# Performance work log

Hardware: AMD Instinct MI355X
Metric: run time of the kernel (lower is better)

## Reference

```python
"""One inference step (DEPTH layers) of a hybrid decoder trunk: parallel Mamba-2 SSD mixer and
multi-scale causal pooling mixer, merged by per-channel sigmoid gates (Griffin style), inside a
macaron pair of half-step SwiGLU FFNs, with Gemma-3n style gated per-layer input embeddings.

Inputs:
  x_prompt   (BATCH, SEQ, D_MODEL)            new sequences, positions 0..SEQ-1
  x_sample   (DEC_BATCH, DEC_SEQ, D_MODEL)    new tokens at positions PAST_LEN..PAST_LEN+DEC_SEQ-1
  state_ssm  (DEPTH, DEC_BATCH, N_HEADS, HEAD_DIM, D_STATE)  SSD recurrent state after PAST_LEN tokens
  state_conv (DEPTH, DEC_BATCH, CONV_W-1, CONV_DIM)          last CONV_W-1 pre-conv x/B/C rows
  state_pool (DEPTH, DEC_BATCH, POOL_BUF, POOL_DIM)          last POOL_BUF pooling-input rows
  p_prompt   (DEPTH, BATCH, SEQ, PLE_DIM), p_sample (DEPTH, DEC_BATCH, DEC_SEQ, PLE_DIM)
  followed by the layer weights (leading DEPTH axis) and the final norm gain.

Output tuple:
  (y_prompt    (BATCH, SEQ, D_MODEL),
   y_sample    (DEC_BATCH, DEC_SEQ, D_MODEL),
   ssm_prompt  (DEPTH, BATCH, N_HEADS, HEAD_DIM, D_STATE),
   conv_prompt (DEPTH, BATCH, CONV_W-1, CONV_DIM),
   pool_prompt (DEPTH, BATCH, POOL_BUF, POOL_DIM),
   ssm_sample  (DEPTH, DEC_BATCH, N_HEADS, HEAD_DIM, D_STATE),
   conv_sample (DEPTH, DEC_BATCH, CONV_W-1, CONV_DIM),
   pool_sample (DEPTH, DEC_BATCH, POOL_BUF, POOL_DIM))
"""
import math
import jax, jax.numpy as jnp
from jax import lax
import numpy as np

D_MODEL = 1024
BATCH = 8
SEQ = 2048
DEPTH = 1
DEC_BATCH = 128
DEC_SEQ = 8
PAST_LEN = 16384

D_INNER = 2 * D_MODEL
HEAD_DIM = 64
N_HEADS = D_INNER // HEAD_DIM
N_GROUPS = 8
HEADS_PER_GROUP = N_HEADS // N_GROUPS
D_STATE = 128
CONV_W = 4
CONV_DIM = D_INNER + 2 * N_GROUPS * D_STATE
CHUNK = 128
POOL_DIM = D_MODEL
POOL_WINDOWS = (2, 4, 8, 16)
N_POOL_GROUPS = len(POOL_WINDOWS)
POOL_GC = POOL_DIM // N_POOL_GROUPS
POOL_BUF = max(POOL_WINDOWS) - 1
N_BRANCH = 2
IN_DIM = D_INNER + CONV_DIM + N_HEADS + POOL_DIM + N_BRANCH * D_MODEL
D_FF = 2816
PLE_DIM = 256
EPS = 1e-6


def _rmsnorm(x, g):
    xf = x.astype(jnp.float32)
    y = xf * lax.rsqrt(jnp.mean(xf * xf, axis=-1, keepdims=True) + EPS)
    return (y * g.astype(jnp.float32)).astype(x.dtype)


def _swiglu(u, w_gu, w_down):
    gate, up = jnp.split(u @ w_gu, 2, axis=-1)
    return (jax.nn.silu(gate) * up) @ w_down


def _ssd(x, dt, A, Bm, Cm, h0):
    b, l = x.shape[:2]
    q = min(CHUNK, l)
    nc = -(-l // q)
    pad = nc * q - l
    if pad:
        padw = lambda a: jnp.pad(a, [(0, 0), (0, pad)] + [(0, 0)] * (a.ndim - 2))
        x, dt, Bm, Cm = padw(x), padw(dt), padw(Bm), padw(Cm)
    rs = lambda a: a.reshape((b, nc, q) + a.shape[2:])
    x, dt, Bm, Cm = rs(x), rs(dt), rs(Bm), rs(Cm)
    a_cs = jnp.cumsum(dt * A, axis=2)
    causal = jnp.tril(jnp.ones((q, q), dtype=bool))
    diff = a_cs[:, :, :, None] - a_cs[:, :, None, :]
    decay = jnp.exp(jnp.where(causal[:, :, None, None], diff, -jnp.inf))
    cb = jnp.einsum('bcqgn,bcsgn->bcqsg', Cm, Bm).astype(jnp.float32)
    w_in = cb[..., None] * decay * dt[:, :, None]
    y_diag = jnp.einsum('bcqsgr,bcsgrp->bcqgrp', w_in, x)
    decay_s = jnp.exp(a_cs[:, :, -1:] - a_cs)
    xw = (decay_s * dt)[..., None] * x
    st = jnp.einsum('bcsgn,bcsgrp->bcgrpn', Bm, xw).astype(jnp.float32)
    chunk_decay = jnp.exp(a_cs[:, :, -1])

    def step(h, inp):
        d, s = inp
        return d[..., None, None] * h + s, h

    h_last, h_prev = lax.scan(step, h0.astype(jnp.float32),
                              (jnp.moveaxis(chunk_decay, 1, 0), jnp.moveaxis(st, 1, 0)))
    y_off = jnp.einsum('bcqgn,cbgrpn->bcqgrp', Cm, h_prev) * jnp.exp(a_cs)[..., None]
    y = (y_diag + y_off).reshape((b, nc * q) + x.shape[3:])[:, :l]
    return y, h_last


def _pool(v, prev, pos0):
    l = v.shape[1]
    ext = jnp.concatenate([prev.astype(v.dtype), v], axis=1)
    cs = jnp.cumsum(ext.astype(jnp.float32), axis=1)
    cs = jnp.pad(cs, [(0, 0), (1, 0), (0, 0)])
    t = jnp.arange(l)
    outs = []
    for gi, w in enumerate(POOL_WINDOWS):
        sl = slice(gi * POOL_GC, (gi + 1) * POOL_GC)
        s = cs[:, POOL_BUF + 1:POOL_BUF + 1 + l, sl] - cs[:, POOL_BUF + 1 - w:POOL_BUF + 1 - w + l, sl]
        cnt = jnp.minimum(pos0 + t + 1, w).astype(jnp.float32)
        outs.append(s / cnt[None, :, None])
    mean = jnp.concatenate(outs, axis=-1)
    return (mean - v.astype(jnp.float32)).astype(v.dtype), ext[:, -POOL_BUF:]


def _layer(x, p, ssm0, conv0, pool0, pos0,
           norm_ffn1, w_ffn1_gu, w_ffn1_down, norm_mix, w_in, conv_w, conv_b,
           dt_bias, a_log, d_skip, norm_ssd, w_ssd_out, w_pool_group, pool_scale,
           w_pool_out, w_o, norm_ffn2, w_ffn2_gu, w_ffn2_down, norm_ple, w_ple_gate, w_ple):
    b, l, _ = x.shape
    h = x + 0.5 * _swiglu(_rmsnorm(x, norm_ffn1), w_ffn1_gu, w_ffn1_down)
    u = _rmsnorm(h, norm_mix)
    proj = u @ w_in
    cuts = np.cumsum([D_INNER, CONV_DIM, N_HEADS, POOL_DIM]).tolist()
    z, xbc, dt_raw, v, gates = jnp.split(proj, cuts, axis=-1)
    ext = jnp.concatenate([conv0.astype(xbc.dtype), xbc], axis=1)
    conv = conv_b + sum(ext[:, k:k + l] * conv_w[k] for k in range(CONV_W))
    new_conv = ext[:, -(CONV_W - 1):]
    xbc = jax.nn.silu(conv)
    xs, Bm, Cm = jnp.split(xbc, [D_INNER, D_INNER + N_GROUPS * D_STATE], axis=-1)
    xs = xs.reshape(b, l, N_GROUPS, HEADS_PER_GROUP, HEAD_DIM)
    Bm = Bm.reshape(b, l, N_GROUPS, D_STATE)
    Cm = Cm.reshape(b, l, N_GROUPS, D_STATE)
    dt = jax.nn.softplus(dt_raw.astype(jnp.float32) + dt_bias.astype(jnp.float32))
    dt = dt.reshape(b, l, N_GROUPS, HEADS_PER_GROUP)
    A = -jnp.exp(a_log.astype(jnp.float32)).reshape(N_GROUPS, HEADS_PER_GROUP)
    h0 = ssm0.reshape(b, N_GROUPS, HEADS_PER_GROUP, HEAD_DIM, D_STATE)
    y, h_last = _ssd(xs, dt, A, Bm, Cm, h0)
    y = y + d_skip.reshape(N_GROUPS, HEADS_PER_GROUP)[..., None] * xs
    y = y.reshape(b, l, D_INNER).astype(x.dtype) * jax.nn.silu(z)
    y = _rmsnorm(y.reshape(b, l, N_GROUPS, D_INNER // N_GROUPS),
                 norm_ssd.reshape(N_GROUPS, D_INNER // N_GROUPS)).reshape(b, l, D_INNER)
    a_branch = y @ w_ssd_out
    pooled, new_pool = _pool(v, pool0, pos0)
    pooled = jnp.einsum('blgc,gcd->blgd', pooled.reshape(b, l, N_POOL_GROUPS, POOL_GC), w_pool_group)
    b_branch = (pooled.reshape(b, l, POOL_DIM) * pool_scale) @ w_pool_out
    g = jax.nn.sigmoid(gates.astype(jnp.float32)).reshape(b, l, N_BRANCH, D_MODEL).astype(x.dtype)
    h = h + (g[:, :, 0] * a_branch + g[:, :, 1] * b_branch) @ w_o
    h = h + 0.5 * _swiglu(_rmsnorm(h, norm_ffn2), w_ffn2_gu, w_ffn2_down)
    pg = jax.nn.sigmoid((_rmsnorm(h, norm_ple) @ w_ple_gate).astype(jnp.float32)).astype(x.dtype)
    h = h + pg * (p @ w_ple)
    new_ssm = h_last.reshape(b, N_HEADS, HEAD_DIM, D_STATE).astype(ssm0.dtype)
    return h, new_ssm, new_conv, new_pool


def setup_inputs(seed: int = 0) -> dict:
    key = jax.random.key(seed)
    ks = iter(jax.random.split(key, 48))
    f32 = jnp.float32
    nrm = lambda shape, s: jax.random.normal(next(ks), shape, f32) * s
    gain = lambda shape: 1.0 + nrm(shape, 0.02)
    d = {}
    d['x_prompt'] = nrm((BATCH, SEQ, D_MODEL), 1.0)
    d['x_sample'] = nrm((DEC_BATCH, DEC_SEQ, D_MODEL), 1.0)
    d['state_ssm'] = nrm((DEPTH, DEC_BATCH, N_HEADS, HEAD_DIM, D_STATE), 0.1)
    d['state_conv'] = nrm((DEPTH, DEC_BATCH, CONV_W - 1, CONV_DIM), 1.0)
    d['state_pool'] = nrm((DEPTH, DEC_BATCH, POOL_BUF, POOL_DIM), 1.0)
    d['p_prompt'] = nrm((DEPTH, BATCH, SEQ, PLE_DIM), 1.0)
    d['p_sample'] = nrm((DEPTH, DEC_BATCH, DEC_SEQ, PLE_DIM), 1.0)
    d['norm_ffn1'] = gain((DEPTH, D_MODEL))
    d['w_ffn1_gu'] = nrm((DEPTH, D_MODEL, 2 * D_FF), D_MODEL ** -0.5)
    d['w_ffn1_down'] = nrm((DEPTH, D_FF, D_MODEL), D_FF ** -0.5)
    d['norm_mix'] = gain((DEPTH, D_MODEL))
    d['w_in'] = nrm((DEPTH, D_MODEL, IN_DIM), D_MODEL ** -0.5)
    d['conv_w'] = nrm((DEPTH, CONV_W, CONV_DIM), CONV_W ** -0.5)
    d['conv_b'] = nrm((DEPTH, CONV_DIM), 0.01)
    dt0 = jnp.exp(jax.random.uniform(next(ks), (DEPTH, N_HEADS), f32,
                                     minval=math.log(1e-3), maxval=math.log(1e-1)))
    d['dt_bias'] = dt0 + jnp.log(-jnp.expm1(-dt0))
    d['a_log'] = jnp.log(jax.random.uniform(next(ks), (DEPTH, N_HEADS), f32, minval=1.0, maxval=16.0))
    d['d_skip'] = gain((DEPTH, N_HEADS))
    d['norm_ssd'] = gain((DEPTH, D_INNER))
    d['w_ssd_out'] = nrm((DEPTH, D_INNER, D_MODEL), D_INNER ** -0.5)
    d['w_pool_group'] = nrm((DEPTH, N_POOL_GROUPS, POOL_GC, POOL_GC), POOL_GC ** -0.5)
    d['pool_scale'] = gain((DEPTH, POOL_DIM))
    d['w_pool_out'] = nrm((DEPTH, POOL_DIM, D_MODEL), POOL_DIM ** -0.5)
    d['w_o'] = nrm((DEPTH, D_MODEL, D_MODEL), D_MODEL ** -0.5)
    d['norm_ffn2'] = gain((DEPTH, D_MODEL))
    d['w_ffn2_gu'] = nrm((DEPTH, D_MODEL, 2 * D_FF), D_MODEL ** -0.5)
    d['w_ffn2_down'] = nrm((DEPTH, D_FF, D_MODEL), D_FF ** -0.5)
    d['norm_ple'] = gain((DEPTH, D_MODEL))
    d['w_ple_gate'] = nrm((DEPTH, D_MODEL, D_MODEL), D_MODEL ** -0.5)
    d['w_ple'] = nrm((DEPTH, PLE_DIM, D_MODEL), PLE_DIM ** -0.5)
    d['norm_final'] = gain((D_MODEL,))
    return d


def reference(x_prompt, x_sample, state_ssm, state_conv, state_pool, p_prompt, p_sample,
              norm_ffn1, w_ffn1_gu, w_ffn1_down, norm_mix, w_in, conv_w, conv_b,
              dt_bias, a_log, d_skip, norm_ssd, w_ssd_out, w_pool_group, pool_scale,
              w_pool_out, w_o, norm_ffn2, w_ffn2_gu, w_ffn2_down, norm_ple, w_ple_gate,
              w_ple, norm_final):
    hp, hs = x_prompt, x_sample
    ssm_p, conv_p, pool_p, ssm_s, conv_s, pool_s = [], [], [], [], [], []
    for i in range(DEPTH):
        w = (norm_ffn1[i], w_ffn1_gu[i], w_ffn1_down[i], norm_mix[i], w_in[i], conv_w[i], conv_b[i],
             dt_bias[i], a_log[i], d_skip[i], norm_ssd[i], w_ssd_out[i], w_pool_group[i],
             pool_scale[i], w_pool_out[i], w_o[i], norm_ffn2[i], w_ffn2_gu[i], w_ffn2_down[i],
             norm_ple[i], w_ple_gate[i], w_ple[i])
        z_ssm = jnp.zeros((BATCH, N_HEADS, HEAD_DIM, D_STATE), state_ssm.dtype)
        z_conv = jnp.zeros((BATCH, CONV_W - 1, CONV_DIM), hp.dtype)
        z_pool = jnp.zeros((BATCH, POOL_BUF, POOL_DIM), hp.dtype)
        hp, s1, c1, q1 = _layer(hp, p_prompt[i], z_ssm, z_conv, z_pool, 0, *w)
        hs, s2, c2, q2 = _layer(hs, p_sample[i], state_ssm[i], state_conv[i], state_pool[i], PAST_LEN, *w)
        ssm_p.append(s1); conv_p.append(c1); pool_p.append(q1)
        ssm_s.append(s2); conv_s.append(c2); pool_s.append(q2)
    y_prompt = _rmsnorm(hp, norm_final)
    y_sample = _rmsnorm(hs, norm_final)
    return (y_prompt, y_sample, jnp.stack(ssm_p), jnp.stack(conv_p), jnp.stack(pool_p),
            jnp.stack(ssm_s), jnp.stack(conv_s), jnp.stack(pool_s))
```

## Files before the change

kernel.hip:

```cpp
#include <hip/hip_runtime.h>
#include <cstdio>
#include <cstdint>

#define REP_MASK 0x0
#ifndef MK_MULTI_LAUNCH
#define MK_MULTI_LAUNCH 0
#endif

#define GAS __attribute__((address_space(1)))
#define LAS __attribute__((address_space(3)))
typedef unsigned short bf16_t;
typedef short bf16x8 __attribute__((ext_vector_type(8)));
typedef float f32x4 __attribute__((ext_vector_type(4)));
typedef float f32x2 __attribute__((ext_vector_type(2)));
typedef unsigned u32x4 __attribute__((ext_vector_type(4)));
typedef unsigned u32x2 __attribute__((ext_vector_type(2)));
typedef GAS unsigned gu32;

constexpr int DM = 1024, BATCH = 8, SEQ = 2048, DECB = 128, DECS = 8;
constexpr int MP = BATCH * SEQ, MS = DECB * DECS, M = MP + MS;
constexpr int DI = 2048, HD = 64, NH = 32, NG = 8, HPG = 4, DSTATE = 128, CD = 4096;
constexpr int PD = 1024, PBUF = 15, DFF = 2816, PLE = 256;
constexpr int IN_DIM = 9248, NIN = 9472;
constexpr float EPS = 1e-6f;
constexpr int NWAVES = 8, NTHREADS = 512;

constexpr size_t MiB = 1u << 20;
constexpr size_t WS_CTL = 0, CTL_ZERO_BYTES = 1 * MiB;
constexpr size_t WS_STATS_A = 2 * MiB, WS_STATS_B = 4 * MiB, WS_DT = 6 * MiB, WS_CDEC = 9 * MiB;
constexpr size_t WS_WGU1 = 10 * MiB, WS_WD1 = 21 * MiB, WS_WIN = 27 * MiB, WS_WSSO = 46 * MiB, WS_W2 = 50 * MiB, WS_WO = 52 * MiB,
                 WS_WGU2 = 54 * MiB, WS_WD2 = 65 * MiB, WS_WPG = 71 * MiB, WS_WPLE = 73 * MiB, WS_PB = 74 * MiB, WS_WPOT = 480 * MiB, WS_WGRP = 483 * MiB;
constexpr size_t WS_Z = 84 * MiB, WS_XBC = 152 * MiB, WS_V = 288 * MiB, WS_GATES = 322 * MiB, WS_HB = 390 * MiB, WS_HPREV = 424 * MiB, WS_HALO = 488 * MiB, WS_END = 492 * MiB;
constexpr size_t WS_ACT = WS_XBC, WS_T1 = WS_XBC, WS_MERGED = WS_V, WS_Q = WS_GATES, WS_XB = WS_HB, WS_POOLED = WS_HB;
static_assert(WS_STATS_A + (size_t)M * 16 * 4 <= WS_STATS_B && WS_STATS_B + (size_t)M * 16 * 4 <= WS_DT && WS_DT + (size_t)M * 32 * 4 <= WS_WGU1, "ws map (small)");
static_assert(WS_WGU1 + (size_t)2 * DFF * DM * 2 <= WS_WD1 && WS_WD1 + (size_t)DM * DFF * 2 <= WS_WIN && WS_WIN + (size_t)NIN * DM * 2 <= WS_WSSO && WS_WSSO + (size_t)DM * DI * 2 <= WS_W2, "ws map (w1)");
static_assert(WS_WGU2 + (size_t)2 * DFF * DM * 2 <= WS_WD2 && WS_WD2 + (size_t)DM * DFF * 2 <= WS_WPG && WS_WPLE + (size_t)DM * PLE * 2 <= WS_PB && WS_PB + (size_t)M * PLE * 2 <= WS_Z, "ws map (w2)");
static_assert(WS_Z + (size_t)M * DI * 2 <= WS_XBC && WS_XBC + (size_t)M * CD * 2 <= WS_V && WS_V + (size_t)M * PD * 2 <= WS_GATES && WS_GATES + (size_t)M * 2 * DM * 2 <= WS_HB &&
              WS_HB + (size_t)M * DM * 2 <= WS_HPREV && WS_HPREV + (size_t)BATCH * 16 * NH * HD * DSTATE * 2 <= WS_END, "ws map (act)");
static_assert(WS_ACT + (size_t)M * DFF * 2 <= WS_V && WS_T1 + (size_t)M * DM * 4 <= WS_V, "ws overlays");
constexpr int CW_BAR = 4096;

constexpr size_t O_Y = 0, O_SSM_P = (size_t)M * DM, O_CONV_P = O_SSM_P + (size_t)BATCH * NH * HD * DSTATE, O_POOL_P = O_CONV_P + (size_t)BATCH * 3 * CD,
                 O_SSM_S = O_POOL_P + (size_t)BATCH * PBUF * PD, O_CONV_S = O_SSM_S + (size_t)DECB * NH * HD * DSTATE, O_POOL_S = O_CONV_S + (size_t)DECB * 3 * CD,
                 O_END = O_POOL_S + (size_t)DECB * PBUF * PD;

constexpr int RING_BYTES = 131072, LDSCTL_OFF = RING_BYTES, MISC_OFF = LDSCTL_OFF + 320, LDS_BYTES = 147456;

#define RLX_AGENT __ATOMIC_RELAXED, __HIP_MEMORY_SCOPE_AGENT
#define LDS_WAIT() asm volatile("s_waitcnt lgkmcnt(0)" ::: "memory")
#define VM_WAIT() asm volatile("s_waitcnt vmcnt(0)" ::: "memory")

__device__ __forceinline__ unsigned f2bf(float f) { unsigned u = __builtin_bit_cast(unsigned, f); return (u + 0x7fffu + ((u >> 16) & 1u)) >> 16; }
__device__ __forceinline__ unsigned cvt_pk_bf16(float lo, float hi);
__device__ __forceinline__ unsigned pk2(float lo, float hi) { return cvt_pk_bf16(lo, hi); }
__device__ __forceinline__ float bf2f(unsigned b) { return __builtin_bit_cast(float, b << 16); }
__device__ __forceinline__ float bflo(unsigned w) { return __builtin_bit_cast(float, w << 16); }
__device__ __forceinline__ float bfhi(unsigned w) { return __builtin_bit_cast(float, w & 0xffff0000u); }
typedef __bf16 bf16x2_t __attribute__((ext_vector_type(2)));
__device__ __forceinline__ unsigned cvt_pk_bf16(float lo, float hi) { const bf16x2_t v = {(__bf16)lo, (__bf16)hi}; return __builtin_bit_cast(unsigned, v); }
__device__ __forceinline__ float sigm_f(float x) { return __builtin_amdgcn_rcpf(1.0f + __expf(-x)); }
__device__ __forceinline__ float silu_f(float x) { return x * __builtin_amdgcn_rcpf(1.0f + __expf(-x)); }
__device__ __forceinline__ float wave_sum(float v) {
#pragma unroll
    for (int o = 1; o < 64; o <<= 1) v += __shfl_xor(v, o);
    return v;
}

struct Frame {
    LAS unsigned char* lds;
    volatile LAS unsigned* MISC;
    gu32* ctl;
    int tid, lane, wave, vcu, G;
    unsigned char* ws;
    float* out;
    const float* in[30];
};
enum { I_XP = 0, I_XS, I_SSM, I_CONV, I_POOL, I_PP, I_PS, I_NFFN1, I_WGU1, I_WD1, I_NMIX, I_WIN, I_CONVW, I_CONVB, I_DTB, I_ALOG, I_DSKIP, I_NSSD, I_WSSO, I_WPGRP, I_PSCALE,
       I_WPOUT, I_WO, I_NFFN2, I_WGU2, I_WD2, I_NPLE, I_WPG, I_WPLE, I_NFINAL };

namespace pg8 {
constexpr int BM = 256, BK = 64, HALF = 128, HTB = HALF * BK * 2, STAGE_BYTES = 8 * HTB, NXCD = 8, WGM = 8;
__host__ __device__ __forceinline__ int lds_byte(int r, int c) { const int st = (r >> 4) * 2 + (c >> 5), rr = r & 15, cc = c & 31, ob = rr * 64 + cc * 2; return st * 1024 + (ob ^ (((ob >> 9) & 1) << 5)); }
__host__ __device__ __forceinline__ void stage_rc(int b, int& R, int& C) { const int st = b / 1024, sb = b % 1024, swz = sb ^ (((sb >> 9) & 1) << 5); R = (st >> 1) * 16 + swz / 64; C = (st & 1) * 32 + (swz % 64) / 2; }
__host__ __device__ __forceinline__ int perm32(int rho) { const int n = rho >> 4, i = rho & 15; return 8 * (i >> 2) + 4 * n + (i & 3); }
struct Unit { int pm, pn; };
struct Gemm { const bf16_t* A; const bf16_t* Bt; int M, N, K; int lda; int a_pn_step; };
struct StaticOrder {
    int nM, nN, nwg, G, c;
    __host__ __device__ void init(int M_, int N_, int G_, int c_) { nM = M_ / BM; nN = N_ / BM; nwg = nM * nN; G = G_; c = c_; }
    __host__ __device__ void init_tail(int M_, int N_, int G_, int c_) { init(M_, N_, G_, (G_ - 1) - c_); }
    __host__ __device__ bool next(int i, Unit& u) const {
        const long L = (long)i * G + c; if (L >= nwg) return false;
        int wgid = (int)L; { const int q = nwg / NXCD, r = nwg % NXCD, xcd = wgid % NXCD, off = wgid / NXCD; wgid = (xcd < r ? xcd * (q + 1) : r * (q + 1) + (xcd - r) * q) + off; }
        const int nig = WGM * nN, gid = wgid / nig, fm = gid * WGM, gsz = (nM - fm) < WGM ? (nM - fm) : WGM;
        u.pm = fm + ((wgid % nig) % gsz); u.pn = (wgid % nig) / gsz; return true;
    }
};

enum EpiKind { EK_GU = 1, EK_RES = 2, EK_WIN = 3, EK_T1 = 4, EK_MERGE = 5, EK_BF16 = 6, EK_PLE = 7 };
struct Epi {
    const float* stats_in;
    float* stats_out;
    bf16_t* obf;
    float* of32;
    const float* res_p; const float* res_s;
    const bf16_t* gates;
    const bf16_t* q;
    bf16_t *Z, *XBC, *V, *GATES, *HALO; float* DT; const float* dt_bias; float *conv_p, *conv_s, *pool_p, *pool_s;
    int kind; int ldo; float coef; int pad;
};

__device__ __forceinline__ u32x4 pack8(const f32x4 a, const f32x4 b) { u32x4 w; w.x = cvt_pk_bf16(a[0], a[1]); w.y = cvt_pk_bf16(a[2], a[3]); w.z = cvt_pk_bf16(b[0], b[1]); w.w = cvt_pk_bf16(b[2], b[3]); return w; }
__device__ __forceinline__ void unpack8(const u32x4 w, f32x4& a, f32x4& b) { a = (f32x4){bflo(w.x), bfhi(w.x), bflo(w.y), bfhi(w.y)}; b = (f32x4){bflo(w.z), bfhi(w.z), bflo(w.w), bfhi(w.w)}; }

__device__ __forceinline__ float row_rs(const float* stats, int row) {
    if (!stats) return 1.0f;
    const GAS f32x4* sp = (const GAS f32x4*)(stats + (size_t)row * 16);
    const f32x4 a = sp[0], b = sp[1], c = sp[2], d = sp[3]; const f32x4 s = (a + b) + (c + d);
    return __builtin_amdgcn_rsqf(((s[0] + s[1]) + (s[2] + s[3])) * (1.0f / 1024.0f) + EPS);
}
__device__ __forceinline__ float softplus_f(float x) { const float e = __expf(-fabsf(x)); const float l = (e < 0.01f) ? e * (1.0f - e * (0.5f - e * (1.0f / 3.0f))) : __logf(1.0f + e); return fmaxf(x, 0.f) + l; }

__device__ __forceinline__ void epilogue(const Epi& E, const f32x4 (&acc)[2][2][4][2], const Unit& u, int wr, int wc, int fr, int fq) {
    const int rowb = u.pm * BM + wr * 64 + fr;
    const int cin = wc * 32 + 8 * fq;
    if (E.kind == EK_GU) {
#pragma unroll
        for (int ai = 0; ai < 2; ++ai)
#pragma unroll
            for (int m = 0; m < 4; ++m) { const int row = rowb + ai * HALF + m * 16; const float r = row_rs(E.stats_in, row);
                const f32x4 g0 = acc[ai][0][m][0] * r, u0 = acc[ai][1][m][0] * r, g1 = acc[ai][0][m][1] * r, u1 = acc[ai][1][m][1] * r;
                const f32x4 o0 = (f32x4){silu_f(g0[0]) * u0[0], silu_f(g0[1]) * u0[1], silu_f(g0[2]) * u0[2], silu_f(g0[3]) * u0[3]};
                const f32x4 o1 = (f32x4){silu_f(g1[0]) * u1[0], silu_f(g1[1]) * u1[1], silu_f(g1[2]) * u1[2], silu_f(g1[3]) * u1[3]};
                *(GAS u32x4*)(E.obf + (size_t)row * E.ldo + u.pn * HALF + cin) = pack8(o0, o1); }
    } else if (E.kind == EK_RES) {
#pragma unroll
        for (int ai = 0; ai < 2; ++ai)
#pragma unroll
            for (int m = 0; m < 4; ++m) { const int row = rowb + ai * HALF + m * 16;
                const float* rp = (row < MP) ? E.res_p + (size_t)row * DM : E.res_s + (size_t)(row - MP) * DM;
                float ss = 0.f;
#pragma unroll
                for (int bj = 0; bj < 2; ++bj) { const int col = u.pn * BM + bj * HALF + cin;
                    const f32x4 r0 = *(const GAS f32x4*)(rp + col), r1 = *(const GAS f32x4*)(rp + col + 4);
                    const f32x4 h0 = r0 + acc[ai][bj][m][0] * E.coef, h1 = r1 + acc[ai][bj][m][1] * E.coef;
                    *(GAS f32x4*)(E.of32 + (size_t)row * DM + col) = h0; *(GAS f32x4*)(E.of32 + (size_t)row * DM + col + 4) = h1;
                    *(GAS u32x4*)(E.obf + (size_t)row * DM + col) = pack8(h0, h1);
                    ss += (h0[0] * h0[0] + h0[1] * h0[1]) + (h0[2] * h0[2] + h0[3] * h0[3]) + (h1[0] * h1[0] + h1[1] * h1[1]) + (h1[2] * h1[2] + h1[3] * h1[3]); }
                ss += __shfl_xor(ss, 16); ss += __shfl_xor(ss, 32);
                if (fq == 0) *(GAS float*)(E.stats_out + (size_t)row * 16 + u.pn * 4 + wc) = ss; }
    } else if (E.kind == EK_WIN) {
        const int pn = u.pn;
        if (pn < 8) {
            const int colt = pn * BM + cin;
#pragma unroll
            for (int ai = 0; ai < 2; ++ai)
#pragma unroll
                for (int m = 0; m < 4; ++m) { const int row = rowb + ai * HALF + m * 16; const float r = row_rs(E.stats_in, row);
#pragma unroll
                    for (int bj = 0; bj < 2; ++bj) { f32x4 v0 = acc[ai][bj][m][0] * r, v1 = acc[ai][bj][m][1] * r;
#pragma unroll
                        for (int j = 0; j < 4; ++j) { v0[j] = silu_f(v0[j]); v1[j] = silu_f(v1[j]); }
                        *(GAS u32x4*)(E.Z + (size_t)row * DI + colt + bj * HALF) = pack8(v0, v1); } }
        } else if (pn >= 28 && pn < 36) {
            const int colt = (pn - 28) * BM + cin;
#pragma unroll
            for (int ai = 0; ai < 2; ++ai)
#pragma unroll
                for (int m = 0; m < 4; ++m) { const int row = rowb + ai * HALF + m * 16; const float r = row_rs(E.stats_in, row);
#pragma unroll
                    for (int bj = 0; bj < 2; ++bj) { f32x4 v0 = acc[ai][bj][m][0] * r, v1 = acc[ai][bj][m][1] * r;
#pragma unroll
                        for (int j = 0; j < 4; ++j) { v0[j] = sigm_f(v0[j]); v1[j] = sigm_f(v1[j]); }
                        *(GAS u32x4*)(E.GATES + (size_t)row * (2 * DM) + colt + bj * HALF) = pack8(v0, v1); } }
        } else if (pn < 28) {
            const bool isx = pn < 24; bf16_t* const O = isx ? E.XBC : E.V; const int ldo = isx ? CD : PD; const int colt = (isx ? pn - 8 : pn - 24) * BM + cin;
            const int keep = isx ? 3 : PBUF;
#pragma unroll
            for (int ai = 0; ai < 2; ++ai)
#pragma unroll
                for (int m = 0; m < 4; ++m) { const int row = rowb + ai * HALF + m * 16; const float r = row_rs(E.stats_in, row);
                    float* sp = nullptr;
                    if (row < MP) { const int sb = row >> 11, st = row & (SEQ - 1); if (st >= SEQ - keep) sp = (isx ? E.conv_p : E.pool_p) + ((size_t)sb * keep + (st - (SEQ - keep))) * ldo + colt; }
                    else { const int sb = (row - MP) >> 3, st = (row - MP) & 7; const int si = st - (DECS - keep); if (si >= 0) sp = (isx ? E.conv_s : E.pool_s) + ((size_t)sb * keep + si) * ldo + colt; }
                    bf16_t* hp = nullptr;
                    if (isx && row < MP) { const int st = row & (SEQ - 1), tm = st & 127; if (tm >= 125 && st < SEQ - 3) hp = E.HALO + ((((size_t)(row >> 11) * 16 + (st >> 7) + 1) * 3 + (tm - 125)) * CD) + colt; }
#pragma unroll
                    for (int bj = 0; bj < 2; ++bj) { const f32x4 v0 = acc[ai][bj][m][0] * r, v1 = acc[ai][bj][m][1] * r;
                        const u32x4 pk = pack8(v0, v1);
                        *(GAS u32x4*)(O + (size_t)row * ldo + colt + bj * HALF) = pk;
                        if (hp) *(GAS u32x4*)(hp + bj * HALF) = pk;
                        if (sp) { *(GAS f32x4*)(sp + bj * HALF) = v0; *(GAS f32x4*)(sp + bj * HALF + 4) = v1; } } }
        } else if (wc == 0) {
            const f32x4 b0 = *(const GAS f32x4*)(E.dt_bias + 8 * fq), b1 = *(const GAS f32x4*)(E.dt_bias + 8 * fq + 4);
#pragma unroll
            for (int ai = 0; ai < 2; ++ai)
#pragma unroll
                for (int m = 0; m < 4; ++m) { const int row = rowb + ai * HALF + m * 16; const float r = row_rs(E.stats_in, row);
                    f32x4 v0 = acc[ai][0][m][0] * r + b0, v1 = acc[ai][0][m][1] * r + b1;
#pragma unroll
                    for (int j = 0; j < 4; ++j) { v0[j] = softplus_f(v0[j]); v1[j] = softplus_f(v1[j]); }
                    *(GAS f32x4*)(E.DT + (size_t)row * 32 + 8 * fq) = v0; *(GAS f32x4*)(E.DT + (size_t)row * 32 + 8 * fq + 4) = v1; }
        }
    } else if (E.kind == EK_T1) {
#pragma unroll
        for (int ai = 0; ai < 2; ++ai)
#pragma unroll
            for (int m = 0; m < 4; ++m) { const int row = rowb + ai * HALF + m * 16;
#pragma unroll
                for (int bj = 0; bj < 2; ++bj) { const int col = u.pn * BM + bj * HALF + cin;
                    f32x4 g0, g1; unpack8(*(const GAS u32x4*)(E.gates + (size_t)row * (2 * DM) + col), g0, g1);
                    *(GAS f32x4*)(E.of32 + (size_t)row * DM + col) = g0 * acc[ai][bj][m][0]; *(GAS f32x4*)(E.of32 + (size_t)row * DM + col + 4) = g1 * acc[ai][bj][m][1]; } }
    } else if (E.kind == EK_MERGE) {
#pragma unroll
        for (int ai = 0; ai < 2; ++ai)
#pragma unroll
            for (int m = 0; m < 4; ++m) { const int row = rowb + ai * HALF + m * 16;
#pragma unroll
                for (int bj = 0; bj < 2; ++bj) { const int col = u.pn * BM + bj * HALF + cin;
                    f32x4 g0, g1; unpack8(*(const GAS u32x4*)(E.gates + (size_t)row * (2 * DM) + DM + col), g0, g1);
                    const f32x4 t0 = *(const GAS f32x4*)(E.res_p + (size_t)row * DM + col), t1 = *(const GAS f32x4*)(E.res_p + (size_t)row * DM + col + 4);
                    *(GAS u32x4*)(E.obf + (size_t)row * DM + col) = pack8(t0 + g0 * acc[ai][bj][m][0], t1 + g1 * acc[ai][bj][m][1]); } }
    } else if (E.kind == EK_BF16) {
#pragma unroll
        for (int ai = 0; ai < 2; ++ai)
#pragma unroll
            for (int m = 0; m < 4; ++m) { const int row = rowb + ai * HALF + m * 16;
#pragma unroll
                for (int bj = 0; bj < 2; ++bj) { const int col = u.pn * BM + bj * HALF + cin;
                    *(GAS u32x4*)(E.obf + (size_t)row * E.ldo + col) = pack8(acc[ai][bj][m][0], acc[ai][bj][m][1]); } }
    } else if (E.kind == EK_PLE) {
#pragma unroll
        for (int ai = 0; ai < 2; ++ai)
#pragma unroll
            for (int m = 0; m < 4; ++m) { const int row = rowb + ai * HALF + m * 16; const float r = row_rs(E.stats_in, row);
                float ss = 0.f;
#pragma unroll
                for (int bj = 0; bj < 2; ++bj) { const int col = u.pn * BM + bj * HALF + cin;
                    f32x4 q0, q1; unpack8(*(const GAS u32x4*)(E.q + (size_t)row * DM + col), q0, q1);
                    const f32x4 r0 = *(const GAS f32x4*)(E.of32 + (size_t)row * DM + col), r1 = *(const GAS f32x4*)(E.of32 + (size_t)row * DM + col + 4);
                    f32x4 h0, h1;
#pragma unroll
                    for (int j = 0; j < 4; ++j) { h0[j] = r0[j] + sigm_f(acc[ai][bj][m][0][j] * r) * q0[j]; h1[j] = r1[j] + sigm_f(acc[ai][bj][m][1][j] * r) * q1[j]; }
                    *(GAS f32x4*)(E.of32 + (size_t)row * DM + col) = h0; *(GAS f32x4*)(E.of32 + (size_t)row * DM + col + 4) = h1;
                    ss += (h0[0] * h0[0] + h0[1] * h0[1]) + (h0[2] * h0[2] + h0[3] * h0[3]) + (h1[0] * h1[0] + h1[1] * h1[1]) + (h1[2] * h1[2] + h1[3] * h1[3]); }
                ss += __shfl_xor(ss, 16); ss += __shfl_xor(ss, 32);
                if (fq == 0) *(GAS float*)(E.stats_out + (size_t)row * 16 + u.pn * 4 + wc) = ss; }
    }
}


__device__ __forceinline__ void epi_seg(const Epi& E, int row, int col, f32x4 v0, f32x4 v1, int lane) {
    if (E.kind == EK_RES) {
        const float* rp = ((row < MP) ? E.res_p + (size_t)row * DM : E.res_s + (size_t)(row - MP) * DM) + col;
        const f32x4 h0 = *(const GAS f32x4*)rp + v0 * E.coef, h1 = *(const GAS f32x4*)(rp + 4) + v1 * E.coef;
        *(GAS f32x4*)(E.of32 + (size_t)row * DM + col) = h0; *(GAS f32x4*)(E.of32 + (size_t)row * DM + col + 4) = h1;
        *(GAS u32x4*)(E.obf + (size_t)row * DM + col) = pack8(h0, h1);
        float ss = (h0[0] * h0[0] + h0[1] * h0[1]) + (h0[2] * h0[2] + h0[3] * h0[3]) + (h1[0] * h1[0] + h1[1] * h1[1]) + (h1[2] * h1[2] + h1[3] * h1[3]);
        ss += __shfl_xor(ss, 1); ss += __shfl_xor(ss, 2); ss += __shfl_xor(ss, 4);
        if ((lane & 7) == 0) *(GAS float*)(E.stats_out + (size_t)row * 16 + (col >> 6)) = ss;
    } else if (E.kind == EK_T1) {
        f32x4 g0, g1; unpack8(*(const GAS u32x4*)(E.gates + (size_t)row * (2 * DM) + col), g0, g1);
        *(GAS f32x4*)(E.of32 + (size_t)row * DM + col) = g0 * v0; *(GAS f32x4*)(E.of32 + (size_t)row * DM + col + 4) = g1 * v1;
    } else if (E.kind == EK_MERGE) {
        f32x4 g0, g1; unpack8(*(const GAS u32x4*)(E.gates + (size_t)row * (2 * DM) + DM + col), g0, g1);
        const f32x4 t0 = *(const GAS f32x4*)(E.res_p + (size_t)row * DM + col), t1 = *(const GAS f32x4*)(E.res_p + (size_t)row * DM + col + 4);
        *(GAS u32x4*)(E.obf + (size_t)row * DM + col) = pack8(t0 + g0 * v0, t1 + g1 * v1);
    } else if (E.kind == EK_BF16) {
        *(GAS u32x4*)(E.obf + (size_t)row * E.ldo + col) = pack8(v0, v1);
    } else if (E.kind == EK_PLE) {
        const float r = row_rs(E.stats_in, row);
        f32x4 q0, q1; unpack8(*(const GAS u32x4*)(E.q + (size_t)row * DM + col), q0, q1);
        const f32x4 r0 = *(const GAS f32x4*)(E.of32 + (size_t)row * DM + col), r1 = *(const GAS f32x4*)(E.of32 + (size_t)row * DM + col + 4);
        f32x4 h0, h1;
#pragma unroll
        for (int j = 0; j < 4; ++j) { h0[j] = r0[j] + sigm_f(v0[j] * r) * q0[j]; h1[j] = r1[j] + sigm_f(v1[j] * r) * q1[j]; }
        *(GAS f32x4*)(E.of32 + (size_t)row * DM + col) = h0; *(GAS f32x4*)(E.of32 + (size_t)row * DM + col + 4) = h1;
        float ss = (h0[0] * h0[0] + h0[1] * h0[1]) + (h0[2] * h0[2] + h0[3] * h0[3]) + (h1[0] * h1[0] + h1[1] * h1[1]) + (h1[2] * h1[2] + h1[3] * h1[3]);
        ss += __shfl_xor(ss, 1); ss += __shfl_xor(ss, 2); ss += __shfl_xor(ss, 4);
        if ((lane & 7) == 0) *(GAS float*)(E.stats_out + (size_t)row * 16 + (col >> 6)) = ss;
    }
}
__device__ __forceinline__ void gemm_small(LAS unsigned char* lds, const Gemm g, const Epi& E, int row_base, int nrows, int G, int c) {
    const int tid = threadIdx.x, wid = __builtin_amdgcn_readfirstlane(tid >> 6), lane = tid & 63, ql = lane & 15, gq = lane >> 4;
    const int K = g.K, nkt = K / 64, ntn = g.N / 64, ntiles = (nrows / 64) * ntn;
    for (int v = c; v < ntiles; v += G) {
        const int r0 = row_base + 64 * (v / ntn), c0 = 64 * (v % ntn);
        f32x4 acc[4][4];
#pragma unroll
        for (int m = 0; m < 4; ++m)
#pragma unroll
            for (int n = 0; n < 4; ++n) acc[m][n] = (f32x4){0.f, 0.f, 0.f, 0.f};
        const bf16_t* const ap = g.A + (size_t)(r0 + ql) * g.lda + 8 * gq;
        const bf16_t* const bp = g.Bt + (size_t)(c0 + ql) * K + 8 * gq;
        bf16x8 af[4][2], bf[4][2];
        if (wid < nkt) {
#pragma unroll
            for (int m = 0; m < 4; ++m)
#pragma unroll
                for (int ks = 0; ks < 2; ++ks) { af[m][ks] = *(const GAS bf16x8*)(ap + (size_t)(16 * m) * g.lda + 64 * wid + 32 * ks); bf[m][ks] = *(const GAS bf16x8*)(bp + (size_t)(16 * m) * K + 64 * wid + 32 * ks); }
        }
        for (int kt = wid; kt < nkt; kt += 8) {
            bf16x8 an[4][2], bn[4][2];
            const int kn = (kt + 8 < nkt) ? kt + 8 : kt;
#pragma unroll
            for (int m = 0; m < 4; ++m)
#pragma unroll
                for (int ks = 0; ks < 2; ++ks) { an[m][ks] = *(const GAS bf16x8*)(ap + (size_t)(16 * m) * g.lda + 64 * kn + 32 * ks); bn[m][ks] = *(const GAS bf16x8*)(bp + (size_t)(16 * m) * K + 64 * kn + 32 * ks); }
#pragma unroll
            for (int ks = 0; ks < 2; ++ks)
#pragma unroll
                for (int m = 0; m < 4; ++m)
#pragma unroll
                    for (int n = 0; n < 4; ++n) acc[m][n] = __builtin_amdgcn_mfma_f32_16x16x32_bf16(bf[n][ks], af[m][ks], acc[m][n], 0, 0, 0);
#pragma unroll
            for (int m = 0; m < 4; ++m)
#pragma unroll
                for (int ks = 0; ks < 2; ++ks) { af[m][ks] = an[m][ks]; bf[m][ks] = bn[m][ks]; }
        }
        LAS f32x4* const slab = (LAS f32x4*)(lds + wid * 16384);
#pragma unroll
        for (int m = 0; m < 4; ++m)
#pragma unroll
            for (int n = 0; n < 4; ++n) slab[(16 * m + ql) * 16 + ((4 * n + gq) ^ ql)] = acc[m][n];
        __syncthreads();
        const int rr = 8 * wid + (lane >> 3), ch0 = 2 * (lane & 7);
        f32x4 v0 = (f32x4){0.f, 0.f, 0.f, 0.f}, v1 = v0;
#pragma unroll
        for (int s8 = 0; s8 < 8; ++s8) { const LAS f32x4* sl = (const LAS f32x4*)(lds + s8 * 16384) + rr * 16; v0 += sl[ch0 ^ (rr & 15)]; v1 += sl[(ch0 + 1) ^ (rr & 15)]; }
        epi_seg(E, r0 + rr, c0 + 8 * (lane & 7), v0, v1, lane);
        __syncthreads();
    }
}

__device__ __forceinline__ void gemm_phase(LAS unsigned char* lds, const Gemm g, const StaticOrder& S, const Epi& E) {
    const int tid = threadIdx.x, wid = __builtin_amdgcn_readfirstlane(tid >> 6), lane = tid & 63, wr = wid >> 2, wc = wid & 3, fr = lane & 15, fq = lane >> 4;
    const int K = g.K, nt = K / BK;
    unsigned voffA[2], voffB[2];
#pragma unroll
    for (int i = 0; i < 2; ++i) { int R, C; stage_rc(tid * 16 + i * 8192, R, C); const int Rb = (R & ~31) + perm32(R & 31);
        voffA[i] = (unsigned)(R * g.lda + C) * 2u; voffB[i] = (unsigned)(Rb * K + C) * 2u; }
    const size_t kstep = (size_t)(BK * 2);
    const size_t hstep = (size_t)HALF * K * 2, hstepA = (size_t)HALF * g.lda * 2;
    const size_t tstep = 2 * hstep, tstepA = 2 * hstepA, pnstepA = (size_t)g.a_pn_step * 2;
    const unsigned ldsw = (unsigned)wid * 1024u;
    const int aoff = lds_byte(wr * 64 + fr, fq * 8), boff = lds_byte(wc * 32 + fr, fq * 8);
#define PG8_SA(b, h) (((b) * 2 + (h)) * HTB)
#define PG8_SB(b, h) ((4 + (b) * 2 + (h)) * HTB)
#define PG8_STAGE(bufoff, gbase, voff) do { _Pragma("unroll") for (int _i = 0; _i < 2; ++_i) \
        __builtin_amdgcn_global_load_lds((const unsigned*)((const char*)(gbase) + (voff)[_i]), (LAS unsigned*)(lds + (bufoff) + ldsw + _i * 8192), 16, 0, 0); } while (0)
#define PG8_LDA(dst, b, h) do { _Pragma("unroll") for (int m = 0; m < 4; ++m) _Pragma("unroll") for (int k = 0; k < 2; ++k) dst[m][k] = *(const LAS bf16x8*)(lds + PG8_SA(b, h) + aoff + m * 2048 + k * 1024); } while (0)
#define PG8_LDB(dst, b, h) do { _Pragma("unroll") for (int n = 0; n < 2; ++n) _Pragma("unroll") for (int k = 0; k < 2; ++k) dst[n][k] = *(const LAS bf16x8*)(lds + PG8_SB(b, h) + boff + n * 2048 + k * 1024); } while (0)
#define PG8_MMA(ai, bj, At, Bt) do { __builtin_amdgcn_s_setprio(1); _Pragma("unroll") for (int m = 0; m < 4; ++m) _Pragma("unroll") for (int n = 0; n < 2; ++n) _Pragma("unroll") for (int k = 0; k < 2; ++k) \
        acc[ai][bj][m][n] = __builtin_amdgcn_mfma_f32_16x16x32_bf16(Bt[n][k], At[m][k], acc[ai][bj][m][n], 0, 0, 0); __builtin_amdgcn_s_setprio(0); } while (0)
#define PG8_WAIT_V(n) asm volatile("s_waitcnt vmcnt(" #n ")" ::: "memory")
#define PG8_WAIT_L(n) asm volatile("s_waitcnt lgkmcnt(" #n ")" ::: "memory")
#define PG8_BAR __builtin_amdgcn_s_barrier()
#define PG8_SCHED __builtin_amdgcn_sched_barrier(0)
    Unit cur, nxt; int ui = 0;
    if (!S.next(0, cur)) return;
    f32x4 acc[2][2][4][2];
#pragma unroll
    for (int a = 0; a < 2; ++a)
#pragma unroll
        for (int b = 0; b < 2; ++b)
#pragma unroll
            for (int m = 0; m < 4; ++m)
#pragma unroll
                for (int n = 0; n < 2; ++n) acc[a][b][m][n] = (f32x4){0.f, 0.f, 0.f, 0.f};
    bf16x8 At[4][2], B0[2][2], B1[2][2];
    const char* cA = (const char*)g.A + (size_t)cur.pm * tstepA + (size_t)cur.pn * pnstepA; const char* cB = (const char*)g.Bt + (size_t)cur.pn * tstep;
    PG8_STAGE(PG8_SB(0, 0), cB, voffB); PG8_STAGE(PG8_SB(0, 1), cB + hstep, voffB); PG8_STAGE(PG8_SA(0, 0), cA, voffA); PG8_STAGE(PG8_SA(0, 1), cA + hstepA, voffA);
    if (wr == 1) PG8_BAR;
    PG8_WAIT_V(2); PG8_BAR;
    PG8_STAGE(PG8_SB(1, 0), cB + kstep, voffB); PG8_STAGE(PG8_SA(1, 0), cA + kstep, voffA); PG8_STAGE(PG8_SB(1, 1), cB + hstep + kstep, voffB);
    PG8_WAIT_V(6); PG8_BAR;
    for (;;) {
        const bool has_next = S.next(ui + 1, nxt);
        const char* nA = has_next ? (const char*)g.A + (size_t)nxt.pm * tstepA + (size_t)nxt.pn * pnstepA : cA; const char* nB = has_next ? (const char*)g.Bt + (size_t)nxt.pn * tstep : cB;
        for (int t = 0; t < nt; t += 2) {
            const bool last = (t == nt - 2);
            const char* a1 = cA + (size_t)(t + 1) * kstep;
            const char* a2 = last ? nA : cA + (size_t)(t + 2) * kstep; const char* b2 = last ? nB : cB + (size_t)(t + 2) * kstep;
            const char* a3 = a2 + kstep; const char* b3 = b2 + kstep;
            PG8_LDB(B0, 0, 0); PG8_LDB(B1, 0, 1); PG8_SCHED; PG8_LDA(At, 0, 0); PG8_STAGE(PG8_SA(1, 1), a1 + hstepA, voffA);
            PG8_WAIT_V(8); PG8_WAIT_L(0); PG8_BAR; PG8_MMA(0, 0, At, B0); PG8_MMA(0, 1, At, B1); PG8_BAR; PG8_SCHED;
            PG8_LDA(At, 0, 1); PG8_STAGE(PG8_SB(0, 0), b2, voffB); PG8_STAGE(PG8_SB(0, 1), b2 + hstep, voffB); PG8_STAGE(PG8_SA(0, 0), a2, voffA);
            PG8_WAIT_V(8); PG8_WAIT_L(0); PG8_BAR; PG8_MMA(1, 0, At, B0); PG8_MMA(1, 1, At, B1); PG8_BAR; PG8_SCHED;
            PG8_LDB(B0, 1, 0); PG8_LDB(B1, 1, 1); PG8_SCHED; PG8_LDA(At, 1, 0); PG8_STAGE(PG8_SA(0, 1), a2 + hstepA, voffA);
            PG8_WAIT_V(8); PG8_WAIT_L(0); PG8_BAR; PG8_MMA(0, 0, At, B0); PG8_MMA(0, 1, At, B1); PG8_BAR; PG8_SCHED;
            PG8_LDA(At, 1, 1); PG8_STAGE(PG8_SB(1, 0), b3, voffB); PG8_STAGE(PG8_SB(1, 1), b3 + hstep, voffB); PG8_STAGE(PG8_SA(1, 0), a3, voffA);
            PG8_WAIT_V(8); PG8_WAIT_L(0); PG8_BAR; PG8_MMA(1, 0, At, B0); PG8_MMA(1, 1, At, B1); PG8_BAR; PG8_SCHED;
        }
        if (wr == 0) PG8_BAR;
        epilogue(E, acc, cur, wr, wc, fr, fq);
        if (!has_next) break;
#pragma unroll
        for (int a = 0; a < 2; ++a)
#pragma unroll
            for (int b = 0; b < 2; ++b)
#pragma unroll
                for (int m = 0; m < 4; ++m)
#pragma unroll
                    for (int n = 0; n < 2; ++n) acc[a][b][m][n] = (f32x4){0.f, 0.f, 0.f, 0.f};
        cur = nxt; cA = nA; cB = nB; ++ui;
        if (wr == 1) PG8_BAR;
    }
    PG8_WAIT_V(0);
    PG8_BAR;
#undef PG8_SA
#undef PG8_SB
#undef PG8_STAGE
#undef PG8_LDA
#undef PG8_LDB
#undef PG8_MMA
#undef PG8_WAIT_V
#undef PG8_WAIT_L
#undef PG8_BAR
#undef PG8_SCHED
}
}

#define XB_TMO      128
#define XB_XCNT(j)  (256  + 64 * (j))
#define XB_XSUB(j)  (1280 + 64 * (j))
#define XB_XGEN(j)  (2304 + 64 * (j))
#define XB_TOP      3328
#define XB_TOPGEN   3392
#define XCD_BAR_WORDS 3456
#define XB_SPIN_CAP (1u << 18)
__device__ __forceinline__ unsigned xb_ld(unsigned* p)              { return __hip_atomic_load(p, __ATOMIC_RELAXED, __HIP_MEMORY_SCOPE_AGENT); }
__device__ __forceinline__ unsigned xb_add(unsigned* p, unsigned v) { return __hip_atomic_fetch_add(p, v, __ATOMIC_RELAXED, __HIP_MEMORY_SCOPE_AGENT); }
__device__ __forceinline__ unsigned xb_xcc_id() { return (unsigned)__builtin_amdgcn_s_getreg((3 << 11) | 20) & 0xFu; }
#define XB_SPIN(cond, bar) do { unsigned _sp = 0; while (cond) { __builtin_amdgcn_s_sleep(1); \
    if ((++_sp & 255u) == 0u) { if (xb_ld(&(bar)[XB_TMO])) break; if (_sp > XB_SPIN_CAP) { atomicAdd(&(bar)[XB_TMO], 1u); break; } } } } while (0)
struct XcdBarrier { unsigned* bar; unsigned x; volatile LAS unsigned* st; };
__device__ __forceinline__ XcdBarrier xcd_barrier_post(unsigned* bar, volatile LAS unsigned* st) {
    XcdBarrier b; b.bar = bar; b.x = xb_xcc_id(); b.st = st;
    if (threadIdx.x == 0) (void)xb_add(&bar[XB_XCNT(b.x)], 1u);
    return b;
}
__device__ __forceinline__ void xcd_barrier_complete(unsigned* bar, unsigned x, unsigned& nloc, unsigned& nx) {
    const unsigned G = gridDim.x * gridDim.y * gridDim.z;
    unsigned sum, cnt, mine, sp = 0u;
    for (;;) {
        sum = 0u; cnt = 0u; mine = 0u;
#pragma unroll
        for (unsigned j = 0; j < 16; ++j) { const unsigned c = xb_ld(&bar[XB_XCNT(j)]); sum += c; cnt += (c > 0u) ? 1u : 0u; mine = (j == x) ? c : mine; }
        if (sum == G) break;
        __builtin_amdgcn_s_sleep(1);
        if ((++sp & 255u) == 0u) { if (xb_ld(&bar[XB_TMO])) break; if (sp > XB_SPIN_CAP) { atomicAdd(&bar[XB_TMO], 1u); break; } }
    }
    nloc = mine > 0u ? mine : 1u; nx = cnt > 0u ? cnt : 1u;
}
__device__ __forceinline__ void xcd_barrier(const XcdBarrier& b) {
    asm volatile("s_waitcnt vmcnt(0)" ::: "memory");
    __syncthreads();
    if (threadIdx.x == 0) {
        unsigned* bar = b.bar;
        __builtin_amdgcn_s_waitcnt(0);
        unsigned nloc = b.st[0], nx = b.st[1];
        if (nloc == 0u) { xcd_barrier_complete(bar, b.x, nloc, nx); b.st[0] = nloc; b.st[1] = nx; }
        const unsigned old = xb_add(&bar[XB_XSUB(b.x)], 1u);
        const unsigned gen = old / nloc;
        if (old + 1u == (gen + 1u) * nloc) {
            __builtin_amdgcn_fence(__ATOMIC_RELEASE, "agent");
            asm volatile("s_waitcnt vmcnt(0)" ::: "memory");
            const unsigned og = xb_add(&bar[XB_TOP], 1u);
            const unsigned tg = og / nx;
            if (og + 1u == (tg + 1u) * nx) xb_add(&bar[XB_TOPGEN], 1u);
            else XB_SPIN(xb_ld(&bar[XB_TOPGEN]) == tg, bar);
            __builtin_amdgcn_fence(__ATOMIC_ACQUIRE, "agent");
            xb_add(&bar[XB_XGEN(b.x)], 1u);
            asm volatile("s_waitcnt vmcnt(0)" ::: "memory");
        } else {
            XB_SPIN(xb_ld(&bar[XB_XGEN(b.x)]) == gen, bar);
            __builtin_amdgcn_fence(__ATOMIC_ACQUIRE, "agent");
            asm volatile("s_waitcnt vmcnt(0)" ::: "memory");
        }
    }
    __syncthreads();
}

__device__ __forceinline__ void p0_transpose_item(const float* W, int K, int N, const float* gain, bf16_t* WT, int k0, int n0, int drow0, LAS float* scr, int lane) {
#pragma unroll
    for (int i = 0; i < 8; ++i) { const int kk = 8 * i + (lane >> 3), nn = 4 * (lane & 7);
        f32x4 v = *(const GAS f32x4*)(W + (size_t)(k0 + kk) * N + n0 + nn);
        if (gain) v = v * *(const GAS float*)(gain + k0 + kk);
        scr[kk * 33 + nn] = v.x; scr[kk * 33 + nn + 1] = v.y; scr[kk * 33 + nn + 2] = v.z; scr[kk * 33 + nn + 3] = v.w; }
    LDS_WAIT(); asm volatile("" ::: "memory");
    const int c = lane & 7;
#pragma unroll
    for (int j = 0; j < 4; ++j) { const int n = (lane >> 3) + 8 * j; const LAS float* s = scr + (8 * c) * 33 + n;
        u32x4 o; o.x = pk2(s[0 * 33], s[1 * 33]); o.y = pk2(s[2 * 33], s[3 * 33]); o.z = pk2(s[4 * 33], s[5 * 33]); o.w = pk2(s[6 * 33], s[7 * 33]);
        *(GAS u32x4*)(WT + (size_t)(drow0 + n) * K + k0 + 8 * c) = o; }
    LDS_WAIT(); asm volatile("" ::: "memory");
}
__device__ __forceinline__ int map_gu(int n0) { return n0 < DFF ? (n0 / 128) * 256 + (n0 % 128) : ((n0 - DFF) / 128) * 256 + 128 + ((n0 - DFF) % 128); }
__device__ __forceinline__ int map_win(int n0) { return n0 < 6144 ? n0 : (n0 < 6176 ? 9216 + (n0 - 6144) : n0 - 32); }

__device__ __forceinline__ void p0_prologue(Frame& F) {
    LAS float* scr = (LAS float*)(F.lds + F.wave * 16384);
    const int gw = F.vcu * NWAVES + F.wave, NGW = F.G * NWAVES, lane = F.lane;
    bf16_t* const wgu1 = (bf16_t*)(F.ws + WS_WGU1); bf16_t* const wd1 = (bf16_t*)(F.ws + WS_WD1); bf16_t* const win = (bf16_t*)(F.ws + WS_WIN);
    bf16_t* const wsso = (bf16_t*)(F.ws + WS_WSSO); bf16_t* const wo = (bf16_t*)(F.ws + WS_WO); bf16_t* const wgu2 = (bf16_t*)(F.ws + WS_WGU2);
    bf16_t* const wd2 = (bf16_t*)(F.ws + WS_WD2); bf16_t* const wpg = (bf16_t*)(F.ws + WS_WPG); bf16_t* const wple = (bf16_t*)(F.ws + WS_WPLE);
    constexpr int I_GU = (DM / 64) * (2 * DFF / 32), I_D = (DFF / 64) * (DM / 32), I_IN = (DM / 64) * (IN_DIM / 32), I_SSO = (DI / 64) * (DM / 32), I_SQ = (DM / 64) * (DM / 32), I_PLE = (PLE / 64) * (DM / 32);
    constexpr int NITEMS = 2 * I_GU + 2 * I_D + I_IN + I_SSO + 3 * I_SQ + I_PLE;
    bf16_t* const wpot = (bf16_t*)(F.ws + WS_WPOT);
    for (int it = gw; it < NITEMS; it += NGW) {
        int r = it;
        if (r < I_GU) { const int nb = 2 * DFF / 32, kb = r / nb, n0 = (r % nb) * 32; p0_transpose_item(F.in[I_WGU1], DM, 2 * DFF, F.in[I_NFFN1], wgu1, kb * 64, n0, map_gu(n0), scr, lane); continue; } r -= I_GU;
        if (r < I_GU) { const int nb = 2 * DFF / 32, kb = r / nb, n0 = (r % nb) * 32; p0_transpose_item(F.in[I_WGU2], DM, 2 * DFF, F.in[I_NFFN2], wgu2, kb * 64, n0, map_gu(n0), scr, lane); continue; } r -= I_GU;
        if (r < I_D) { const int nb = DM / 32, kb = r / nb, n0 = (r % nb) * 32; p0_transpose_item(F.in[I_WD1], DFF, DM, nullptr, wd1, kb * 64, n0, n0, scr, lane); continue; } r -= I_D;
        if (r < I_D) { const int nb = DM / 32, kb = r / nb, n0 = (r % nb) * 32; p0_transpose_item(F.in[I_WD2], DFF, DM, nullptr, wd2, kb * 64, n0, n0, scr, lane); continue; } r -= I_D;
        if (r < I_IN) { const int nb = IN_DIM / 32, kb = r / nb, n0 = (r % nb) * 32; p0_transpose_item(F.in[I_WIN], DM, IN_DIM, F.in[I_NMIX], win, kb * 64, n0, map_win(n0), scr, lane); continue; } r -= I_IN;
        if (r < I_SSO) { const int nb = DM / 32, kb = r / nb, n0 = (r % nb) * 32; p0_transpose_item(F.in[I_WSSO], DI, DM, F.in[I_NSSD], wsso, kb * 64, n0, n0, scr, lane); continue; } r -= I_SSO;
        if (r < I_SQ) { const int nb = DM / 32, kb = r / nb, n0 = (r % nb) * 32; p0_transpose_item(F.in[I_WO], DM, DM, nullptr, wo, kb * 64, n0, n0, scr, lane); continue; } r -= I_SQ;
        if (r < I_SQ) { const int nb = DM / 32, kb = r / nb, n0 = (r % nb) * 32; p0_transpose_item(F.in[I_WPG], DM, DM, F.in[I_NPLE], wpg, kb * 64, n0, n0, scr, lane); continue; } r -= I_SQ;
        if (r < I_SQ) { const int nb = DM / 32, kb = r / nb, n0 = (r % nb) * 32; p0_transpose_item(F.in[I_WPOUT], PD, DM, F.in[I_PSCALE], wpot, kb * 64, n0, n0, scr, lane); continue; } r -= I_SQ;
        { const int nb = DM / 32, kb = r / nb, n0 = (r % nb) * 32; p0_transpose_item(F.in[I_WPLE], PLE, DM, nullptr, wple, kb * 64, n0, n0, scr, lane); }
    }
    {
        bf16_t* const wgrp = (bf16_t*)(F.ws + WS_WGRP); const float* Wg = F.in[I_WPGRP];
        for (int e = F.vcu * NTHREADS + F.tid; e < 4 * 256 * 256 / 8; e += F.G * NTHREADS) {
            const f32x4 a = *(const GAS f32x4*)(Wg + (size_t)e * 8), b = *(const GAS f32x4*)(Wg + (size_t)e * 8 + 4);
            u32x4 o; o.x = pk2(a.x, a.y); o.y = pk2(a.z, a.w); o.z = pk2(b.x, b.y); o.w = pk2(b.z, b.w);
            *(GAS u32x4*)(wgrp + (size_t)e * 8) = o; }
    }
    {
        bf16_t* const XB = (bf16_t*)(F.ws + WS_XB); bf16_t* const PB = (bf16_t*)(F.ws + WS_PB); float* const stA = (float*)(F.ws + WS_STATS_A);
        for (int m = gw; m < M; m += NGW) {
            const float* xrow = (m < MP) ? F.in[I_XP] + (size_t)m * DM : F.in[I_XS] + (size_t)(m - MP) * DM;
            const GAS f32x4* xr = (const GAS f32x4*)xrow + lane;
            f32x4 v[4]; float s = 0.f;
#pragma unroll
            for (int j = 0; j < 4; ++j) { v[j] = xr[64 * j]; s += (v[j].x * v[j].x + v[j].y * v[j].y) + (v[j].z * v[j].z + v[j].w * v[j].w); }
            s = wave_sum(s);
            GAS u32x2* o8 = (GAS u32x2*)(XB + (size_t)m * DM) + lane;
#pragma unroll
            for (int j = 0; j < 4; ++j) { u32x2 w; w.x = pk2(v[j].x, v[j].y); w.y = pk2(v[j].z, v[j].w); o8[64 * j] = w; }
            if (lane < 16) *(GAS float*)(stA + (size_t)m * 16 + lane) = (lane == 0) ? s : 0.f;
            const float* prow = (m < MP) ? F.in[I_PP] + (size_t)m * PLE : F.in[I_PS] + (size_t)(m - MP) * PLE;
            const f32x4 pv = *((const GAS f32x4*)prow + lane);
            u32x2 w; w.x = pk2(pv.x, pv.y); w.y = pk2(pv.z, pv.w); *((GAS u32x2*)(PB + (size_t)m * PLE) + lane) = w;
        }
    }
}


typedef short v4i16_t __attribute__((ext_vector_type(4)));
constexpr int IMG_B = 0, IMG_C = 32768, IMG_X = 65536, TAB_ACS = RING_BYTES + 1024, TAB_DT = TAB_ACS + 2048, TAB_SD = TAB_DT + 2048;
constexpr int NCHUNK = SEQ / 128;
template <bool XS> __device__ __forceinline__ int img_off(int row, int ch) { return XS ? 256 * row + 16 * (ch ^ ((row & 7) << 1)) : 256 * row + 16 * (ch ^ (((row & 3) << 2) | ((row >> 2) & 3))); }
__device__ __forceinline__ bf16x8 tr_pair(const LAS unsigned char* p0, const LAS unsigned char* p1) {
    const v4i16_t a = __builtin_amdgcn_ds_read_tr16_b64_v4i16((LAS v4i16_t*)p0), b = __builtin_amdgcn_ds_read_tr16_b64_v4i16((LAS v4i16_t*)p1);
    return (bf16x8){a[0], a[1], a[2], a[3], b[0], b[1], b[2], b[3]};
}
__device__ __forceinline__ void ssd_tables(Frame& F, size_t row0, int g) {
    LAS float* const acs = (LAS float*)(F.lds + TAB_ACS); LAS float* const dtl = (LAS float*)(F.lds + TAB_DT); LAS float* const sdec = (LAS float*)(F.lds + TAB_SD);
    const float* const DT = (const float*)(F.ws + WS_DT);
    if (F.wave < 4) {
        const int r = F.wave, lane = F.lane, head = g * HPG + r;
        const float Ah = -__expf(*(const GAS float*)(F.in[I_ALOG] + head));
        const float d0 = *(const GAS float*)(DT + (row0 + 2 * lane) * 32 + head), d1 = *(const GAS float*)(DT + (row0 + 2 * lane + 1) * 32 + head);
        const float a0 = d0 * Ah, a1 = d1 * Ah, loc = a0 + a1;
        float inc = loc;
#pragma unroll
        for (int o = 1; o < 64; o <<= 1) { const float t = __shfl_up(inc, o); if (lane >= o) inc += t; }
        const float exc = inc - loc;
        acs[(2 * lane) * 4 + r] = exc + a0; acs[(2 * lane + 1) * 4 + r] = inc;
        dtl[(2 * lane) * 4 + r] = d0; dtl[(2 * lane + 1) * 4 + r] = d1;
    }
    __syncthreads();
    { const int s = F.tid >> 2, r = F.tid & 3; sdec[s * 4 + r] = __expf(acs[127 * 4 + r] - acs[s * 4 + r]) * dtl[s * 4 + r]; }
    __syncthreads();
}
__device__ __forceinline__ void ssd_fill_conv(Frame& F, size_t row0, int b, int c, int g) {
    const int t = F.tid;
    int kind, cc, run;
    if (t < 256) { kind = 0; cc = t & 31; run = t >> 5; } else if (t < 384) { kind = 1; cc = (t - 256) & 15; run = (t - 256) >> 4; } else { kind = 2; cc = (t - 384) & 15; run = (t - 384) >> 4; }
    const int gch = (kind == 0 ? g * 256 : (kind == 1 ? DI + g * DSTATE : DI + NG * DSTATE + g * DSTATE)) + 8 * cc;
    bf16_t* const XBC = (bf16_t*)(F.ws + WS_XBC); const bf16_t* const HALO = (const bf16_t*)(F.ws + WS_HALO);
    const float* const convw = F.in[I_CONVW]; const float* const convb = F.in[I_CONVB];
    u32x4 raw[19];
#pragma unroll
    for (int i = 0; i < 19; ++i) {
        if (i < 3 && run == 0) { if (c == 0) raw[i] = (u32x4){0u, 0u, 0u, 0u}; else raw[i] = *(const GAS u32x4*)(HALO + ((((size_t)b * 16 + c) * 3 + i) * CD) + gch); }
        else raw[i] = *(const GAS u32x4*)(XBC + (row0 + 16 * run + i - 3) * CD + gch); }
    float cw[4][8], cb[8];
#pragma unroll
    for (int k = 0; k < 4; ++k) { const f32x4 a = *(const GAS f32x4*)(convw + (size_t)k * CD + gch), b_ = *(const GAS f32x4*)(convw + (size_t)k * CD + gch + 4);
        cw[k][0] = a.x; cw[k][1] = a.y; cw[k][2] = a.z; cw[k][3] = a.w; cw[k][4] = b_.x; cw[k][5] = b_.y; cw[k][6] = b_.z; cw[k][7] = b_.w; }
    { const f32x4 a = *(const GAS f32x4*)(convb + gch), b_ = *(const GAS f32x4*)(convb + gch + 4); cb[0] = a.x; cb[1] = a.y; cb[2] = a.z; cb[3] = a.w; cb[4] = b_.x; cb[5] = b_.y; cb[6] = b_.z; cb[7] = b_.w; }
    asm volatile("s_waitcnt vmcnt(0)" ::: "memory");
    __syncthreads();
    LAS unsigned char* const img = F.lds + (kind == 0 ? IMG_X + (cc >> 4) * 32768 : IMG_B);
    const LAS float* const sdec = (const LAS float*)(F.lds + TAB_SD);
    const int chl = cc & 15, hr = cc >> 3;
#pragma unroll
    for (int i = 0; i < 16; ++i) {
        const int s = 16 * run + i;
        float o[8];
#pragma unroll
        for (int j2 = 0; j2 < 4; ++j2) {
            const unsigned w0 = raw[i][j2], w1 = raw[i + 1][j2], w2 = raw[i + 2][j2], w3 = raw[i + 3][j2];
            const float lo = cb[2 * j2] + cw[0][2 * j2] * bflo(w0) + cw[1][2 * j2] * bflo(w1) + cw[2][2 * j2] * bflo(w2) + cw[3][2 * j2] * bflo(w3);
            const float hi = cb[2 * j2 + 1] + cw[0][2 * j2 + 1] * bfhi(w0) + cw[1][2 * j2 + 1] * bfhi(w1) + cw[2][2 * j2 + 1] * bfhi(w2) + cw[3][2 * j2 + 1] * bfhi(w3);
            o[2 * j2] = silu_f(lo); o[2 * j2 + 1] = silu_f(hi);
        }
        u32x4 pk; pk.x = cvt_pk_bf16(o[0], o[1]); pk.y = cvt_pk_bf16(o[2], o[3]); pk.z = cvt_pk_bf16(o[4], o[5]); pk.w = cvt_pk_bf16(o[6], o[7]);
        *(GAS u32x4*)(XBC + (row0 + s) * CD + gch) = pk;
        if (kind == 0) { const float sc = sdec[s * 4 + hr];
            pk.x = cvt_pk_bf16(o[0] * sc, o[1] * sc); pk.y = cvt_pk_bf16(o[2] * sc, o[3] * sc); pk.z = cvt_pk_bf16(o[4] * sc, o[5] * sc); pk.w = cvt_pk_bf16(o[6] * sc, o[7] * sc); }
        if (kind != 2) *(LAS u32x4*)(img + img_off<false>(s, chl)) = pk;
    }
}
__device__ __forceinline__ void ssd_fill_copy(Frame& F, size_t row0, int g) {
    const int t = F.tid;
    int kind, cc, run;
    if (t < 256) { kind = 0; cc = t & 31; run = t >> 5; } else if (t < 384) { kind = 1; cc = (t - 256) & 15; run = (t - 256) >> 4; } else { kind = 2; cc = (t - 384) & 15; run = (t - 384) >> 4; }
    const int gch = (kind == 0 ? g * 256 : (kind == 1 ? DI + g * DSTATE : DI + NG * DSTATE + g * DSTATE)) + 8 * cc;
    const bf16_t* const XBC = (const bf16_t*)(F.ws + WS_XBC);
    u32x4 raw[16];
#pragma unroll
    for (int i = 0; i < 16; ++i) raw[i] = *(const GAS u32x4*)(XBC + (row0 + 16 * run + i) * CD + gch);
    LAS unsigned char* const img = F.lds + (kind == 0 ? IMG_X + (cc >> 4) * 32768 : (kind == 1 ? IMG_B : IMG_C));
    const int chl = cc & 15;
#pragma unroll
    for (int i = 0; i < 16; ++i) { const int s = 16 * run + i; *(LAS u32x4*)(img + (kind == 0 ? img_off<true>(s, chl) : img_off<false>(s, chl))) = raw[i]; }
}
__device__ __forceinline__ void ssd_states_phase(Frame& F) {
    bf16_t* const ST = (bf16_t*)(F.ws + WS_HPREV);
    float* const CDEC = (float*)(F.ws + WS_CDEC);
    const int w = F.wave, lane = F.lane, ql = lane & 15, gq = lane >> 4, qq = ql >> 2, pp = ql & 3, r = w >> 1, nh = w & 1;
    for (int it = F.vcu; it < BATCH * NCHUNK * NG; it += F.G) {
        const int g = it & 7, c = (it >> 3) & (NCHUNK - 1), b = it >> 7;
        const size_t row0 = (size_t)b * SEQ + (size_t)c * 128;
        ssd_tables(F, row0, g);
        ssd_fill_conv(F, row0, b, c, g);
        __syncthreads();
        f32x4 acc[4][4];
#pragma unroll
        for (int i = 0; i < 4; ++i)
#pragma unroll
            for (int j = 0; j < 4; ++j) acc[i][j] = (f32x4){0.f, 0.f, 0.f, 0.f};
        const LAS unsigned char* const bimg = F.lds + IMG_B; const LAS unsigned char* const ximg = F.lds + IMG_X + (r >> 1) * 32768;
#pragma unroll
        for (int ks = 0; ks < 4; ++ks) {
            bf16x8 af[4], xf[4];
            const int rw0 = 32 * ks + 8 * gq + qq;
#pragma unroll
            for (int nf = 0; nf < 4; ++nf) { const int col = 64 * nh + 16 * nf + 4 * pp;
                af[nf] = tr_pair(bimg + img_off<false>(rw0, col >> 3) + 2 * (col & 7), bimg + img_off<false>(rw0 + 4, col >> 3) + 2 * (col & 7)); }
#pragma unroll
            for (int pf = 0; pf < 4; ++pf) { const int col = 64 * (r & 1) + 16 * pf + 4 * pp;
                xf[pf] = tr_pair(ximg + img_off<false>(rw0, col >> 3) + 2 * (col & 7), ximg + img_off<false>(rw0 + 4, col >> 3) + 2 * (col & 7)); }
#pragma unroll
            for (int nf = 0; nf < 4; ++nf)
#pragma unroll
                for (int pf = 0; pf < 4; ++pf) acc[nf][pf] = __builtin_amdgcn_mfma_f32_16x16x32_bf16(af[nf], xf[pf], acc[nf][pf], 0, 0, 0);
        }
        const int head = g * HPG + r;
        bf16_t* const stp = ST + ((((size_t)b * NCHUNK + c) * NH + head) * HD) * DSTATE;
#pragma unroll
        for (int pf = 0; pf < 4; ++pf)
#pragma unroll
            for (int nf = 0; nf < 4; ++nf) { u32x2 o; o.x = cvt_pk_bf16(acc[nf][pf][0], acc[nf][pf][1]); o.y = cvt_pk_bf16(acc[nf][pf][2], acc[nf][pf][3]);
                *(GAS u32x2*)(stp + (size_t)(16 * pf + ql) * DSTATE + 64 * nh + 16 * nf + 4 * gq) = o; }
        if (F.tid < 4) { const LAS float* acs = (const LAS float*)(F.lds + TAB_ACS); *(GAS float*)(CDEC + ((size_t)b * NCHUNK + c) * NH + g * HPG + F.tid) = __expf(acs[127 * 4 + F.tid]); }
        __syncthreads();
    }
}
__device__ __forceinline__ void ssd_scan_phase(Frame& F) {
    bf16_t* const HP = (bf16_t*)(F.ws + WS_HPREV); const float* const CDEC = (const float*)(F.ws + WS_CDEC); float* const hout = F.out + O_SSM_P;
    const int gt = F.vcu * NTHREADS + F.tid, NT = F.G * NTHREADS;
    constexpr int PER = NH * HD * DSTATE / 8;
    for (int e = gt; e < BATCH * PER; e += NT) {
        const int b = e / PER, i8 = e % PER, head = i8 / (HD * DSTATE / 8);
        u32x4 stv[NCHUNK];
#pragma unroll
        for (int c = 0; c < NCHUNK; ++c) stv[c] = *(const GAS u32x4*)(HP + (((size_t)b * NCHUNK + c) * (size_t)PER + i8) * 8);
        f32x4 h0 = (f32x4){0.f, 0.f, 0.f, 0.f}, h1 = h0;
#pragma unroll
        for (int c = 0; c < NCHUNK; ++c) {
            if (c > 0) *(GAS u32x4*)(HP + (((size_t)b * NCHUNK + c) * (size_t)PER + i8) * 8) = pg8::pack8(h0, h1);
            const float d = *(const GAS float*)(CDEC + ((size_t)b * NCHUNK + c) * NH + head);
            f32x4 s0, s1; pg8::unpack8(stv[c], s0, s1);
            h0 = h0 * d + s0; h1 = h1 * d + s1;
        }
        *(GAS f32x4*)(hout + ((size_t)b * PER + i8) * 8) = h0; *(GAS f32x4*)(hout + ((size_t)b * PER + i8) * 8 + 4) = h1;
    }
}
__device__ __forceinline__ void ssd_out_phase(Frame& F) {
    const bf16_t* const HP = (const bf16_t*)(F.ws + WS_HPREV); bf16_t* const ZY = (bf16_t*)(F.ws + WS_Z);
    const int w = F.wave, lane = F.lane, ql = lane & 15, gq = lane >> 4, qq = ql >> 2, pp = ql & 3, q0 = 16 * w;
    const LAS float* const acs = (const LAS float*)(F.lds + TAB_ACS); const LAS float* const dtl = (const LAS float*)(F.lds + TAB_DT);
    int cfo[4], bbo[4], hbo[4], xbo[2][4];
#pragma unroll
    for (int ks = 0; ks < 4; ++ks) { cfo[ks] = IMG_C + img_off<false>(q0 + ql, 4 * ks + gq); bbo[ks] = IMG_B + img_off<false>(ql, 4 * ks + gq); hbo[ks] = img_off<false>(ql, 4 * ks + gq); }
#pragma unroll
    for (int rr = 0; rr < 2; ++rr)
#pragma unroll
        for (int pf = 0; pf < 4; ++pf) xbo[rr][pf] = IMG_X + img_off<true>(4 * gq + qq, 8 * rr + 2 * pf + (pp >> 1)) + 8 * (pp & 1);
    for (int it = F.vcu; it < BATCH * NCHUNK * NG; it += F.G) {
        const int g = it & 7, c = (it >> 3) & (NCHUNK - 1), b = it >> 7;
        const size_t row0 = (size_t)b * SEQ + (size_t)c * 128;
        ssd_tables(F, row0, g);
        ssd_fill_copy(F, row0, g);
        __syncthreads();
        bf16x8 cf[4];
#pragma unroll
        for (int ks = 0; ks < 4; ++ks) cf[ks] = *(const LAS bf16x8*)(F.lds + cfo[ks]);
        bf16_t* const zp = ZY + (row0 + q0 + ql) * DI + g * 256 + 4 * gq;
        const LAS float* const acs_l = acs + 16 * gq; const LAS float* const dtl_l = dtl + 16 * gq;
        f32x4 acc[4][4];
        float aq[4];
#pragma unroll
        for (int r = 0; r < 4; ++r) { aq[r] = acs[(q0 + ql) * 4 + r];
#pragma unroll
            for (int pf = 0; pf < 4; ++pf) acc[r][pf] = (f32x4){0.f, 0.f, 0.f, 0.f}; }
        u32x4 hreg[8];
        if (c > 0) {
            const u32x4* hsrc = (const u32x4*)(HP + ((((size_t)b * NCHUNK + c) * NH + g * HPG) * HD) * DSTATE) + F.tid;
#pragma unroll
            for (int i = 0; i < 8; ++i) hreg[i] = *(const GAS u32x4*)(hsrc + 512 * i);
        }
#pragma unroll
        for (int ks = 0; ks < 4; ++ks) if (2 * ks <= w) {
            f32x4 cb[2];
#pragma unroll
            for (int hf = 0; hf < 2; ++hf) { cb[hf] = (f32x4){0.f, 0.f, 0.f, 0.f};
                if (2 * ks + hf <= w) {
#pragma unroll
                    for (int kn = 0; kn < 4; ++kn) { const bf16x8 bfr = *(const LAS bf16x8*)(F.lds + bbo[kn] + 4096 * (2 * ks + hf)); cb[hf] = __builtin_amdgcn_mfma_f32_16x16x32_bf16(bfr, cf[kn], cb[hf], 0, 0, 0); } } }
#pragma unroll
            for (int r = 0; r < 4; ++r) {
                const float Dh = *(const GAS float*)(F.in[I_DSKIP] + g * HPG + r);
                float v[8];
#pragma unroll
                for (int hf = 0; hf < 2; ++hf) { const int sf = 2 * ks + hf;
#pragma unroll
                    for (int rg = 0; rg < 4; ++rg) { const int sl = 4 * gq + rg;
                        float val = 0.f;
                        if (sf <= w) { const float as = acs_l[64 * sf + 4 * rg + r], d = dtl_l[64 * sf + 4 * rg + r];
                            val = cb[hf][rg] * __expf(aq[r] - as) * d;
                            if (sf == w) { if (sl > ql) val = 0.f; else if (sl == ql) val += Dh; } }
                        v[4 * hf + rg] = val; } }
                u32x4 pk; pk.x = cvt_pk_bf16(v[0], v[1]); pk.y = cvt_pk_bf16(v[2], v[3]); pk.z = cvt_pk_bf16(v[4], v[5]); pk.w = cvt_pk_bf16(v[6], v[7]);
                const bf16x8 wf = __builtin_bit_cast(bf16x8, pk);
#pragma unroll
                for (int pf = 0; pf < 4; ++pf) {
                    const LAS unsigned char* const xb = F.lds + xbo[r & 1][pf] + (r >> 1) * 32768 + 8192 * ks;
                    const bf16x8 xf = tr_pair(xb, xb + 4096);
                    acc[r][pf] = __builtin_amdgcn_mfma_f32_16x16x32_bf16(xf, wf, acc[r][pf], 0, 0, 0); }
            }
        }
        if (c > 0) {
            __syncthreads();
#pragma unroll
            for (int i = 0; i < 8; ++i) { const int e = F.tid + 512 * i, hr_ = e >> 10, p_ = (e >> 4) & 63, ch_ = e & 15;
                *(LAS u32x4*)(F.lds + IMG_X + hr_ * 16384 + img_off<false>(p_, ch_)) = hreg[i]; }
            __syncthreads();
#pragma unroll
            for (int r = 0; r < 4; ++r) { const float eaq = __expf(aq[r]);
#pragma unroll
                for (int pf = 0; pf < 4; ++pf) { f32x4 yo = (f32x4){0.f, 0.f, 0.f, 0.f};
#pragma unroll
                    for (int ks = 0; ks < 4; ++ks) { const bf16x8 hf_ = *(const LAS bf16x8*)(F.lds + IMG_X + r * 16384 + hbo[ks] + 4096 * pf); yo = __builtin_amdgcn_mfma_f32_16x16x32_bf16(hf_, cf[ks], yo, 0, 0, 0); }
                    acc[r][pf] += yo * eaq; } }
        }
        float ssum = 0.f;
#pragma unroll
        for (int r = 0; r < 4; ++r)
#pragma unroll
            for (int pf = 0; pf < 4; ++pf) {
                const u32x2 zz = *(const GAS u32x2*)(zp + r * 64 + 16 * pf);
                const f32x4 y = acc[r][pf] * (f32x4){bflo(zz.x), bfhi(zz.x), bflo(zz.y), bfhi(zz.y)};
                acc[r][pf] = y; ssum += (y[0] * y[0] + y[1] * y[1]) + (y[2] * y[2] + y[3] * y[3]); }
        ssum += __shfl_xor(ssum, 16); ssum += __shfl_xor(ssum, 32);
        const float rsn = __builtin_amdgcn_rsqf(ssum * (1.0f / 256.0f) + EPS);
#pragma unroll
        for (int r = 0; r < 4; ++r)
#pragma unroll
            for (int pf = 0; pf < 4; ++pf) { u32x2 o; o.x = cvt_pk_bf16(acc[r][pf][0] * rsn, acc[r][pf][1] * rsn); o.y = cvt_pk_bf16(acc[r][pf][2] * rsn, acc[r][pf][3] * rsn);
                *(GAS u32x2*)(zp + r * 64 + 16 * pf) = o; }
        __syncthreads();
    }
}

__device__ __forceinline__ void ssd_seq_phase(Frame& F) {
    const int r = F.wave & 3, nh = F.wave >> 2, lane = F.lane, idx = r * 64 + lane;
    LAS float* const bc = (LAS float*)F.lds;
    LAS float* const lxs = bc + 2048;
    LAS float* const yp = bc + 4096;
    LAS float* const ldt = bc + 8192; LAS float* const ssq = bc + 8192 + 32;
    const bf16_t* const XBC = (const bf16_t*)(F.ws + WS_XBC); const bf16_t* const Zs = (const bf16_t*)(F.ws + WS_Z); bf16_t* const YN = (bf16_t*)(F.ws + WS_Z);
    const float* const DT = (const float*)(F.ws + WS_DT);
    const float* const convw = F.in[I_CONVW]; const float* const convb = F.in[I_CONVB];
    for (int it = F.vcu; it < DECB * NG; it += F.G) {
        const int b = it >> 3, g = it & 7, head = g * HPG + r;
        const size_t row0 = (size_t)MP + (size_t)b * DECS;
        const int xch = g * 256 + idx;
        {
            const int ch = (nh == 0) ? ((idx < 128) ? (DI + g * DSTATE + idx) : (DI + NG * DSTATE + g * DSTATE + (idx - 128))) : xch;
            float cw[4];
#pragma unroll
            for (int k = 0; k < 4; ++k) cw[k] = *(const GAS float*)(convw + (size_t)k * CD + ch);
            const float cbv = *(const GAS float*)(convb + ch);
            const float* cs = F.in[I_CONV] + (size_t)b * 3 * CD;
            float x3 = *(const GAS float*)(cs + ch), x2 = *(const GAS float*)(cs + CD + ch), x1 = *(const GAS float*)(cs + 2 * CD + ch);
            LAS float* const dst = (nh == 0) ? bc : lxs;
#pragma unroll
            for (int j = 0; j < 8; ++j) {
                const float xr = bf2f(*(const GAS bf16_t*)(XBC + (row0 + j) * CD + ch));
                const float cx = cbv + cw[0] * x3 + cw[1] * x2 + cw[2] * x1 + cw[3] * xr; x3 = x2; x2 = x1; x1 = xr;
                dst[j * 256 + idx] = silu_f(cx);
            }
            if (nh == 1 && lane < 8) ldt[lane * 4 + r] = *(const GAS float*)(DT + (row0 + lane) * 32 + head);
        }
        __syncthreads();
        {
            const float Ah = -__expf(*(const GAS float*)(F.in[I_ALOG] + head));
            const int pg = lane >> 4, nc = lane & 15;
            f32x4 h[16];
            const float* const hin = F.in[I_SSM] + (((size_t)b * NH + head) * HD + 16 * pg) * DSTATE + 64 * nh + 4 * nc;
#pragma unroll
            for (int i = 0; i < 16; ++i) h[i] = *(const GAS f32x4*)(hin + (size_t)i * DSTATE);
            for (int j = 0; j < 8; ++j) {
                const float dtv = ldt[j * 4 + r], dA = __expf(dtv * Ah);
                const f32x4 Bv = *(const LAS f32x4*)(bc + j * 256 + 64 * nh + 4 * nc), Cv = *(const LAS f32x4*)(bc + j * 256 + 128 + 64 * nh + 4 * nc);
                float part[16];
#pragma unroll
                for (int i4 = 0; i4 < 4; ++i4) { const f32x4 xs4 = *(const LAS f32x4*)(lxs + j * 256 + r * 64 + 16 * pg + 4 * i4);
#pragma unroll
                    for (int k = 0; k < 4; ++k) { const int i = 4 * i4 + k; const float dx = dtv * xs4[k];
                        h[i] = h[i] * dA + Bv * dx;
                        part[i] = (Cv.x * h[i].x + Cv.y * h[i].y) + (Cv.z * h[i].z + Cv.w * h[i].w); } }
#pragma unroll
                for (int i = 0; i < 8; ++i) { const bool up = (nc & 8) != 0; const float keep = up ? part[i + 8] : part[i], send = up ? part[i] : part[i + 8]; part[i] = keep + __shfl_xor(send, 8); }
#pragma unroll
                for (int i = 0; i < 4; ++i) { const bool up = (nc & 4) != 0; const float keep = up ? part[i + 4] : part[i], send = up ? part[i] : part[i + 4]; part[i] = keep + __shfl_xor(send, 4); }
#pragma unroll
                for (int i = 0; i < 2; ++i) { const bool up = (nc & 2) != 0; const float keep = up ? part[i + 2] : part[i], send = up ? part[i] : part[i + 2]; part[i] = keep + __shfl_xor(send, 2); }
                { const bool up = (nc & 1) != 0; const float keep = up ? part[1] : part[0], send = up ? part[0] : part[1]; part[0] = keep + __shfl_xor(send, 1); }
                yp[(j * 2 + nh) * 256 + r * 64 + 16 * pg + nc] = part[0];
            }
            float* const hout = F.out + O_SSM_S + (((size_t)b * NH + head) * HD + 16 * pg) * DSTATE + 64 * nh + 4 * nc;
#pragma unroll
            for (int i = 0; i < 16; ++i) *(GAS f32x4*)(hout + (size_t)i * DSTATE) = h[i];
        }
        __syncthreads();
        float ygv[4];
        {
            const float Dh = *(const GAS float*)(F.in[I_DSKIP] + head);
#pragma unroll
            for (int jj = 0; jj < 4; ++jj) { const int j = 4 * nh + jj;
                const float y = (yp[(j * 2) * 256 + idx] + yp[(j * 2 + 1) * 256 + idx]) + Dh * lxs[j * 256 + idx];
                ygv[jj] = y * bf2f(*(const GAS bf16_t*)(Zs + (row0 + j) * DI + xch));
                const float ss = wave_sum(ygv[jj] * ygv[jj]);
                if (lane == 0) ssq[j * 4 + r] = ss; }
        }
        __syncthreads();
#pragma unroll
        for (int jj = 0; jj < 4; ++jj) { const int j = 4 * nh + jj;
            const f32x4 s4 = *(const LAS f32x4*)(ssq + j * 4);
            const float rsn = __builtin_amdgcn_rsqf(((s4.x + s4.y) + (s4.z + s4.w)) * (1.0f / 256.0f) + EPS);
            *(GAS bf16_t*)(YN + (row0 + j) * DI + xch) = (bf16_t)f2bf(ygv[jj] * rsn); }
        __syncthreads();
    }
}
template <int W> __device__ __forceinline__ void pool_run(const bf16_t* V, bf16_t* PO, int run, int cv) {
    const int row0 = run * 16, t0 = row0 & (SEQ - 1);
    u32x4 raw[16 + W - 1];
#pragma unroll
    for (int e = 0; e < 16 + W - 1; ++e) {
        const int dt_ = e - (W - 1);
        if (t0 + dt_ >= 0) raw[e] = *(const GAS u32x4*)(V + (size_t)(row0 + dt_) * PD + cv); else raw[e] = (u32x4){0u, 0u, 0u, 0u};
    }
    f32x4 s0 = (f32x4){0.f, 0.f, 0.f, 0.f}, s1 = s0;
#pragma unroll
    for (int e = 0; e < W - 1; ++e) { f32x4 x0, x1; pg8::unpack8(raw[e], x0, x1); s0 += x0; s1 += x1; }
#pragma unroll
    for (int i = 0; i < 16; ++i) {
        f32x4 c0, c1; pg8::unpack8(raw[i + W - 1], c0, c1);
        s0 += c0; s1 += c1;
        const int t = t0 + i; const float ic = 1.0f / (float)((t + 1 < W) ? t + 1 : W);
        const f32x4 o0 = s0 * ic - c0, o1 = s1 * ic - c1;
        u32x4 o; o.x = pk2(o0.x, o0.y); o.y = pk2(o0.z, o0.w); o.z = pk2(o1.x, o1.y); o.w = pk2(o1.z, o1.w);
        *(GAS u32x4*)(PO + (size_t)(row0 + i) * PD + cv) = o;
        f32x4 x0, x1; pg8::unpack8(raw[i], x0, x1); s0 -= x0; s1 -= x1;
    }
}
__device__ __forceinline__ void pool_phase(Frame& F) {
    const bf16_t* const V = (const bf16_t*)(F.ws + WS_V); bf16_t* const PO = (bf16_t*)(F.ws + WS_POOLED);
    const float* const sp = F.in[I_POOL];
    const int gt = F.vcu * NTHREADS + F.tid, NT = F.G * NTHREADS;
    for (int e = gt; e < (MP / 16) * 128; e += NT) {
        const int c32 = e & 31, rl = (e >> 5) & 1, grp = (e >> 6) & 3, run = (e >> 8) * 2 + rl, cv = (grp * 32 + c32) * 8;
        if (grp == 0) pool_run<2>(V, PO, run, cv); else if (grp == 1) pool_run<4>(V, PO, run, cv); else if (grp == 2) pool_run<8>(V, PO, run, cv); else pool_run<16>(V, PO, run, cv);
    }
    for (int e = gt; e < MS * 128; e += NT) {
        const int row = MP + (e >> 7), cv = (e & 127) * 8, w = 2 << (cv >> 8);
        const int rr = row - MP, b = rr >> 3, t = rr & 7;
        float s[8];
#pragma unroll
        for (int j = 0; j < 8; ++j) s[j] = 0.f;
        f32x4 c0, c1; pg8::unpack8(*(const GAS u32x4*)(V + (size_t)row * PD + cv), c0, c1);
        for (int k = 0; k < w; ++k) { const int tt = t - k; f32x4 a0, a1;
            if (tt >= 0) pg8::unpack8(*(const GAS u32x4*)(V + (size_t)(row - k) * PD + cv), a0, a1);
            else { const float* p = sp + ((size_t)b * PBUF + (PBUF + tt)) * PD + cv; a0 = *(const GAS f32x4*)p; a1 = *(const GAS f32x4*)(p + 4); }
            s[0] += a0.x; s[1] += a0.y; s[2] += a0.z; s[3] += a0.w; s[4] += a1.x; s[5] += a1.y; s[6] += a1.z; s[7] += a1.w; }
        const float ic = 1.0f / (float)w;
        f32x4 o0 = (f32x4){s[0] * ic, s[1] * ic, s[2] * ic, s[3] * ic} - c0, o1 = (f32x4){s[4] * ic, s[5] * ic, s[6] * ic, s[7] * ic} - c1;
        u32x4 o; o.x = pk2(o0.x, o0.y); o.y = pk2(o0.z, o0.w); o.z = pk2(o1.x, o1.y); o.w = pk2(o1.z, o1.w);
        *(GAS u32x4*)(PO + (size_t)row * PD + cv) = o;
    }
    float* const ops = F.out + O_POOL_S;
    for (int e = gt; e < DECB * 7 * (PD / 4); e += NT) {
        const int c4 = e & 255, i = (e >> 8) % 7, b = (e >> 8) / 7;
        *(GAS f32x4*)(ops + ((size_t)b * PBUF + i) * PD + c4 * 4) = *(const GAS f32x4*)(sp + ((size_t)b * PBUF + 8 + i) * PD + c4 * 4);
    }
}
__device__ __forceinline__ void final_phase(Frame& F) {
    const int gw = F.vcu * NWAVES + F.wave, NGW = F.G * NWAVES, lane = F.lane;
    const float* const st = (const float*)(F.ws + WS_STATS_A); const float* const gf = F.in[I_NFINAL];
    f32x4 gv[4];
#pragma unroll
    for (int j = 0; j < 4; ++j) gv[j] = *((const GAS f32x4*)gf + lane + 64 * j);
    for (int m = gw; m < M; m += NGW) {
        const GAS f32x4* sp = (const GAS f32x4*)(st + (size_t)m * 16);
        const f32x4 a = sp[0], b = sp[1], c = sp[2], d = sp[3]; const f32x4 s = (a + b) + (c + d);
        const float rs = __builtin_amdgcn_rsqf(((s[0] + s[1]) + (s[2] + s[3])) * (1.0f / 1024.0f) + EPS);
        GAS f32x4* yr = (GAS f32x4*)(F.out + (size_t)m * DM) + lane;
#pragma unroll
        for (int j = 0; j < 4; ++j) yr[64 * j] = yr[64 * j] * rs * gv[j];
    }
}

constexpr int NPHASES = 15;
struct Args { const float* in[30]; float* out; unsigned char* ws; int ph_lo, ph_hi, li, pad; };
__global__ void __launch_bounds__(NTHREADS, 2) mk_fwd(Args args) {
    extern __shared__ __attribute__((aligned(16))) unsigned char lds[];
    Frame F;
    F.lds = (LAS unsigned char*)lds;
    F.MISC = (volatile LAS unsigned*)(F.lds + MISC_OFF);
    F.tid = threadIdx.x; F.lane = F.tid & 63; F.wave = __builtin_amdgcn_readfirstlane(F.tid >> 6);
    F.G = gridDim.x; { const int bx = blockIdx.x; F.vcu = (F.G % 8 == 0) ? (bx % 8) * (F.G / 8) + bx / 8 : bx; }
    F.ws = args.ws; F.out = args.out; F.ctl = (gu32*)(args.ws + WS_CTL);
#pragma unroll
    for (int i = 0; i < 30; ++i) F.in[i] = args.in[i];
    for (int u = F.tid; u < (LDS_BYTES - LDSCTL_OFF) / 4; u += NTHREADS) ((LAS unsigned*)(F.lds + LDSCTL_OFF))[u] = 0u;
    __syncthreads();
    const int lo = args.ph_lo, hi = args.ph_hi;
    XcdBarrier bar; bar.bar = (unsigned*)(F.ctl + CW_BAR); bar.x = 0; bar.st = nullptr;
    if (hi - lo > 1) bar = xcd_barrier_post((unsigned*)(F.ctl + CW_BAR), F.MISC + 8);
#ifndef PHMASK
#define PHMASK 0x7fff
#endif
#define IN(k) (((PHMASK >> (k)) & 1) && lo <= (k) && (k) < hi)
#define SEAM(k) do { if (IN(k) && IN((k) + 1)) xcd_barrier(bar); } while (0)
#define PH_BEGIN(k) if (IN(k)) { auto body_ = [&]() __attribute__((always_inline))
#define PH_END(k) ; body_(); if ((REP_MASK >> (k)) & 1) { xcd_barrier(bar); body_(); } } SEAM(k);

    bf16_t* const XB = (bf16_t*)(F.ws + WS_XB); bf16_t* const HB = (bf16_t*)(F.ws + WS_HB); bf16_t* const ACT = (bf16_t*)(F.ws + WS_ACT);
    bf16_t* const Zb = (bf16_t*)(F.ws + WS_Z); bf16_t* const XBCb = (bf16_t*)(F.ws + WS_XBC); bf16_t* const Vb = (bf16_t*)(F.ws + WS_V); bf16_t* const GATES = (bf16_t*)(F.ws + WS_GATES);
    bf16_t* const POOLED = (bf16_t*)(F.ws + WS_POOLED); bf16_t* const MERGED = (bf16_t*)(F.ws + WS_MERGED); bf16_t* const Qb = (bf16_t*)(F.ws + WS_Q); bf16_t* const PB = (bf16_t*)(F.ws + WS_PB);
    float* const T1 = (float*)(F.ws + WS_T1); float* const stA = (float*)(F.ws + WS_STATS_A); float* const stB = (float*)(F.ws + WS_STATS_B); float* const DTb = (float*)(F.ws + WS_DT);
    float* const H = F.out + O_Y;
    pg8::StaticOrder S;

    PH_BEGIN(0) { p0_prologue(F); } PH_END(0)
    PH_BEGIN(1) {
        pg8::Gemm g{XB, (const bf16_t*)(F.ws + WS_WGU1), M, 2 * DFF, DM, DM, 0}; S.init(M, 2 * DFF, F.G, (int)blockIdx.x);
        pg8::Epi E{}; E.kind = pg8::EK_GU; E.stats_in = stA; E.obf = ACT; E.ldo = DFF;
        pg8::gemm_phase(F.lds, g, S, E);
        pg8::Gemm g2{(const bf16_t*)(F.ws + WS_WPOT), (const bf16_t*)(F.ws + WS_WGRP), DM, DM, 256, DM, 256}; S.init_tail(DM, DM, F.G, (int)blockIdx.x);
        pg8::Epi E2{}; E2.kind = pg8::EK_BF16; E2.obf = (bf16_t*)(F.ws + WS_W2); E2.ldo = DM;
        pg8::gemm_phase(F.lds, g2, S, E2);
    } PH_END(1)
    PH_BEGIN(2) {
        pg8::Gemm g{ACT, (const bf16_t*)(F.ws + WS_WD1), M, DM, DFF, DFF, 0}; S.init(MP, DM, F.G, (int)blockIdx.x);
        pg8::Epi E{}; E.kind = pg8::EK_RES; E.coef = 0.5f; E.res_p = F.in[I_XP]; E.res_s = F.in[I_XS]; E.of32 = H; E.obf = HB; E.stats_out = stB;
        pg8::gemm_phase(F.lds, g, S, E);
        pg8::gemm_small(F.lds, g, E, MP, MS, F.G, (int)blockIdx.x);
    } PH_END(2)
    PH_BEGIN(3) {
        pg8::Gemm g{HB, (const bf16_t*)(F.ws + WS_WIN), M, NIN, DM, DM, 0}; S.init(M, NIN, F.G, (int)blockIdx.x);
        pg8::Epi E{}; E.kind = pg8::EK_WIN; E.stats_in = stB; E.Z = Zb; E.XBC = XBCb; E.V = Vb; E.GATES = GATES; E.HALO = (bf16_t*)(F.ws + WS_HALO); E.DT = DTb; E.dt_bias = F.in[I_DTB];
        E.conv_p = F.out + O_CONV_P; E.conv_s = F.out + O_CONV_S; E.pool_p = F.out + O_POOL_P; E.pool_s = F.out + O_POOL_S;
        pg8::gemm_phase(F.lds, g, S, E);
    } PH_END(3)
    PH_BEGIN(4) { ssd_states_phase(F); pool_phase(F); } PH_END(4)
    PH_BEGIN(5) { ssd_scan_phase(F); } PH_END(5)
    PH_BEGIN(6) { ssd_out_phase(F); ssd_seq_phase(F); } PH_END(6)
    PH_BEGIN(7) {
        pg8::Gemm g{Zb, (const bf16_t*)(F.ws + WS_WSSO), M, DM, DI, DI, 0}; S.init(MP, DM, F.G, (int)blockIdx.x);
        pg8::Epi E{}; E.kind = pg8::EK_T1; E.gates = GATES; E.of32 = T1;
        pg8::gemm_phase(F.lds, g, S, E);
        pg8::gemm_small(F.lds, g, E, MP, MS, F.G, (int)blockIdx.x);
    } PH_END(7)
    PH_BEGIN(8) {
        pg8::Gemm g{POOLED, (const bf16_t*)(F.ws + WS_W2), M, DM, DM, DM, 0}; S.init(MP, DM, F.G, (int)blockIdx.x);
        pg8::Epi E{}; E.kind = pg8::EK_MERGE; E.gates = GATES; E.res_p = T1; E.obf = MERGED;
        pg8::gemm_phase(F.lds, g, S, E);
        pg8::gemm_small(F.lds, g, E, MP, MS, F.G, (int)blockIdx.x);
    } PH_END(8)
    PH_BEGIN(9) {
        pg8::Gemm g{MERGED, (const bf16_t*)(F.ws + WS_WO), M, DM, DM, DM, 0}; S.init(MP, DM, F.G, (int)blockIdx.x);
        pg8::Epi E{}; E.kind = pg8::EK_RES; E.coef = 1.0f; E.res_p = H; E.res_s = H + (size_t)MP * DM; E.of32 = H; E.obf = HB; E.stats_out = stA;
        pg8::gemm_phase(F.lds, g, S, E);
        pg8::gemm_small(F.lds, g, E, MP, MS, F.G, (int)blockIdx.x);
    } PH_END(9)
    PH_BEGIN(10) {
        pg8::Gemm g{HB, (const bf16_t*)(F.ws + WS_WGU2), M, 2 * DFF, DM, DM, 0}; S.init(M, 2 * DFF, F.G, (int)blockIdx.x);
        pg8::Epi E{}; E.kind = pg8::EK_GU; E.stats_in = stA; E.obf = ACT; E.ldo = DFF;
        pg8::gemm_phase(F.lds, g, S, E);
    } PH_END(10)
    PH_BEGIN(11) {
        pg8::Gemm g{ACT, (const bf16_t*)(F.ws + WS_WD2), M, DM, DFF, DFF, 0}; S.init(MP, DM, F.G, (int)blockIdx.x);
        pg8::Epi E{}; E.kind = pg8::EK_RES; E.coef = 0.5f; E.res_p = H; E.res_s = H + (size_t)MP * DM; E.of32 = H; E.obf = HB; E.stats_out = stB;
        pg8::gemm_phase(F.lds, g, S, E);
        pg8::gemm_small(F.lds, g, E, MP, MS, F.G, (int)blockIdx.x);
    } PH_END(11)
    PH_BEGIN(12) {
        pg8::Gemm g{PB, (const bf16_t*)(F.ws + WS_WPLE), M, DM, PLE, PLE, 0}; S.init(MP, DM, F.G, (int)blockIdx.x);
        pg8::Epi E{}; E.kind = pg8::EK_BF16; E.obf = Qb; E.ldo = DM;
        pg8::gemm_phase(F.lds, g, S, E);
        pg8::gemm_small(F.lds, g, E, MP, MS, F.G, (int)blockIdx.x);
    } PH_END(12)
    PH_BEGIN(13) {
        pg8::Gemm g{HB, (const bf16_t*)(F.ws + WS_WPG), M, DM, DM, DM, 0}; S.init(MP, DM, F.G, (int)blockIdx.x);
        pg8::Epi E{}; E.kind = pg8::EK_PLE; E.stats_in = stB; E.q = Qb; E.of32 = H; E.stats_out = stA;
        pg8::gemm_phase(F.lds, g, S, E);
        pg8::gemm_small(F.lds, g, E, MP, MS, F.G, (int)blockIdx.x);
    } PH_END(13)
    PH_BEGIN(14) { final_phase(F); } PH_END(14)
#undef IN
#undef SEAM
#undef PH_BEGIN
#undef PH_END
}

extern "C" void kernel_launch(void* const* d_in, const int* in_sizes, int n_in, void* d_out, int out_size, void* d_ws, size_t ws_size, hipStream_t stream) {
    static int grid = 0;
    if (grid == 0) {
        if (n_in != 30 || in_sizes[0] != MP * DM || (size_t)out_size != O_END || ws_size < WS_END) {
            fprintf(stderr, "kernel_launch: shape mismatch: n_in %d in0 %d out %d ws %zu (need %zu)\n", n_in, n_in > 0 ? in_sizes[0] : -1, out_size, ws_size, (size_t)WS_END); grid = -1; return; }
        int dev = 0, cus = 0, per_cu = 0;
        if (hipGetDevice(&dev) != hipSuccess || hipDeviceGetAttribute(&cus, hipDeviceAttributeMultiprocessorCount, dev) != hipSuccess) { grid = -1; return; }
        if (hipFuncSetAttribute((const void*)mk_fwd, hipFuncAttributeMaxDynamicSharedMemorySize, LDS_BYTES) != hipSuccess) { fprintf(stderr, "kernel_launch: hipFuncSetAttribute failed\n"); grid = -1; return; }
        if (hipOccupancyMaxActiveBlocksPerMultiprocessor(&per_cu, (const void*)mk_fwd, NTHREADS, LDS_BYTES) != hipSuccess || per_cu < 1)
            fprintf(stderr, "kernel_launch: occupancy query reports %d workgroups per CU\n", per_cu);
        (void)hipGetLastError();
        grid = cus;
    }
    if (grid < 0) return;
    if (hipMemsetAsync((char*)d_ws + WS_CTL, 0, CTL_ZERO_BYTES, stream) != hipSuccess) { fprintf(stderr, "kernel_launch: memset failed\n"); return; }
    Args a{};
    for (int i = 0; i < 30; ++i) a.in[i] = (const float*)d_in[i];
    a.out = (float*)d_out; a.ws = (unsigned char*)d_ws;
#if MK_MULTI_LAUNCH
    for (int ph = 0; ph < NPHASES; ++ph) { a.ph_lo = ph; a.ph_hi = ph + 1; a.li = ph;
        hipLaunchKernelGGL(mk_fwd, dim3(grid), dim3(NTHREADS), LDS_BYTES, stream, a); }
#else
    a.ph_lo = 0; a.ph_hi = NPHASES; a.li = 0;
    hipLaunchKernelGGL(mk_fwd, dim3(grid), dim3(NTHREADS), LDS_BYTES, stream, a);
#endif
}
```

Measured before the change: 1.719 ms.

## Fuse SSD-out and pool-out GEMMs, keep residual in bf16, merge PLE phase

Merges the SSD output projection and pooling output projection into one dual-K GEMM phase whose epilogue applies both sigmoid gates, which removes the fp32 T1 intermediate. The residual stream now stays in bf16 (HB) through the middle phases instead of being read and written as fp32 H. The PLE projection GEMM moves into the scan phase, and pooled output now uses the output buffer as scratch. Together these drop two grid barriers and cut memory traffic, at the cost of bf16 rounding on the residual and extra aliasing risk. The SSD scan's hprev loads also move later to shorten register live ranges.

Measured after the change: 1.615 ms. -6.1%, faster.

```diff
diff --git a/kernel.hip b/kernel.hip
--- a/kernel.hip
+++ b/kernel.hip
@@ -31,13 +31,13 @@
 constexpr size_t WS_WGU1 = 10 * MiB, WS_WD1 = 21 * MiB, WS_WIN = 27 * MiB, WS_WSSO = 46 * MiB, WS_W2 = 50 * MiB, WS_WO = 52 * MiB,
                  WS_WGU2 = 54 * MiB, WS_WD2 = 65 * MiB, WS_WPG = 71 * MiB, WS_WPLE = 73 * MiB, WS_PB = 74 * MiB, WS_WPOT = 480 * MiB, WS_WGRP = 483 * MiB;
 constexpr size_t WS_Z = 84 * MiB, WS_XBC = 152 * MiB, WS_V = 288 * MiB, WS_GATES = 322 * MiB, WS_HB = 390 * MiB, WS_HPREV = 424 * MiB, WS_HALO = 488 * MiB, WS_END = 492 * MiB;
-constexpr size_t WS_ACT = WS_XBC, WS_T1 = WS_XBC, WS_MERGED = WS_V, WS_Q = WS_GATES, WS_XB = WS_HB, WS_POOLED = WS_HB;
+constexpr size_t WS_ACT = WS_XBC, WS_T1 = WS_XBC, WS_MERGED = 220 * MiB, WS_Q = WS_V, WS_XB = WS_HB;
 static_assert(WS_STATS_A + (size_t)M * 16 * 4 <= WS_STATS_B && WS_STATS_B + (size_t)M * 16 * 4 <= WS_DT && WS_DT + (size_t)M * 32 * 4 <= WS_WGU1, "ws map (small)");
 static_assert(WS_WGU1 + (size_t)2 * DFF * DM * 2 <= WS_WD1 && WS_WD1 + (size_t)DM * DFF * 2 <= WS_WIN && WS_WIN + (size_t)NIN * DM * 2 <= WS_WSSO && WS_WSSO + (size_t)DM * DI * 2 <= WS_W2, "ws map (w1)");
 static_assert(WS_WGU2 + (size_t)2 * DFF * DM * 2 <= WS_WD2 && WS_WD2 + (size_t)DM * DFF * 2 <= WS_WPG && WS_WPLE + (size_t)DM * PLE * 2 <= WS_PB && WS_PB + (size_t)M * PLE * 2 <= WS_Z, "ws map (w2)");
 static_assert(WS_Z + (size_t)M * DI * 2 <= WS_XBC && WS_XBC + (size_t)M * CD * 2 <= WS_V && WS_V + (size_t)M * PD * 2 <= WS_GATES && WS_GATES + (size_t)M * 2 * DM * 2 <= WS_HB &&
               WS_HB + (size_t)M * DM * 2 <= WS_HPREV && WS_HPREV + (size_t)BATCH * 16 * NH * HD * DSTATE * 2 <= WS_END, "ws map (act)");
-static_assert(WS_ACT + (size_t)M * DFF * 2 <= WS_V && WS_T1 + (size_t)M * DM * 4 <= WS_V, "ws overlays");
+static_assert(WS_ACT + (size_t)M * DFF * 2 <= WS_V && WS_T1 + (size_t)M * DM * 4 <= WS_MERGED && WS_MERGED + (size_t)M * DM * 2 <= WS_V, "ws overlays");
 constexpr int CW_BAR = 4096;
 
 constexpr size_t O_Y = 0, O_SSM_P = (size_t)M * DM, O_CONV_P = O_SSM_P + (size_t)BATCH * NH * HD * DSTATE, O_POOL_P = O_CONV_P + (size_t)BATCH * 3 * CD,
@@ -104,6 +104,7 @@
     bf16_t* obf;
     float* of32;
     const float* res_p; const float* res_s;
+    const bf16_t* res_bf;
     const bf16_t* gates;
     const bf16_t* q;
     bf16_t *Z, *XBC, *V, *GATES, *HALO; float* DT; const float* dt_bias; float *conv_p, *conv_s, *pool_p, *pool_s;
@@ -138,13 +139,13 @@
         for (int ai = 0; ai < 2; ++ai)
 #pragma unroll
             for (int m = 0; m < 4; ++m) { const int row = rowb + ai * HALF + m * 16;
-                const float* rp = (row < MP) ? E.res_p + (size_t)row * DM : E.res_s + (size_t)(row - MP) * DM;
                 float ss = 0.f;
 #pragma unroll
                 for (int bj = 0; bj < 2; ++bj) { const int col = u.pn * BM + bj * HALF + cin;
-                    const f32x4 r0 = *(const GAS f32x4*)(rp + col), r1 = *(const GAS f32x4*)(rp + col + 4);
+                    f32x4 r0, r1;
+                    if (E.res_p) { const float* rp = (row < MP) ? E.res_p + (size_t)row * DM : E.res_s + (size_t)(row - MP) * DM; r0 = *(const GAS f32x4*)(rp + col); r1 = *(const GAS f32x4*)(rp + col + 4); }
+                    else unpack8(*(const GAS u32x4*)(E.res_bf + (size_t)row * DM + col), r0, r1);
                     const f32x4 h0 = r0 + acc[ai][bj][m][0] * E.coef, h1 = r1 + acc[ai][bj][m][1] * E.coef;
-                    *(GAS f32x4*)(E.of32 + (size_t)row * DM + col) = h0; *(GAS f32x4*)(E.of32 + (size_t)row * DM + col + 4) = h1;
                     *(GAS u32x4*)(E.obf + (size_t)row * DM + col) = pack8(h0, h1);
                     ss += (h0[0] * h0[0] + h0[1] * h0[1]) + (h0[2] * h0[2] + h0[3] * h0[3]) + (h1[0] * h1[0] + h1[1] * h1[1]) + (h1[2] * h1[2] + h1[3] * h1[3]); }
                 ss += __shfl_xor(ss, 16); ss += __shfl_xor(ss, 32);
@@ -210,7 +211,7 @@
 #pragma unroll
                 for (int bj = 0; bj < 2; ++bj) { const int col = u.pn * BM + bj * HALF + cin;
                     f32x4 g0, g1; unpack8(*(const GAS u32x4*)(E.gates + (size_t)row * (2 * DM) + col), g0, g1);
-                    *(GAS f32x4*)(E.of32 + (size_t)row * DM + col) = g0 * acc[ai][bj][m][0]; *(GAS f32x4*)(E.of32 + (size_t)row * DM + col + 4) = g1 * acc[ai][bj][m][1]; } }
+                    *(GAS u32x4*)(E.obf + (size_t)row * DM + col) = pack8(g0 * acc[ai][bj][m][0], g1 * acc[ai][bj][m][1]); } }
     } else if (E.kind == EK_MERGE) {
 #pragma unroll
         for (int ai = 0; ai < 2; ++ai)
@@ -219,7 +220,7 @@
 #pragma unroll
                 for (int bj = 0; bj < 2; ++bj) { const int col = u.pn * BM + bj * HALF + cin;
                     f32x4 g0, g1; unpack8(*(const GAS u32x4*)(E.gates + (size_t)row * (2 * DM) + DM + col), g0, g1);
-                    const f32x4 t0 = *(const GAS f32x4*)(E.res_p + (size_t)row * DM + col), t1 = *(const GAS f32x4*)(E.res_p + (size_t)row * DM + col + 4);
+                    f32x4 t0, t1; unpack8(*(const GAS u32x4*)(E.res_bf + (size_t)row * DM + col), t0, t1);
                     *(GAS u32x4*)(E.obf + (size_t)row * DM + col) = pack8(t0 + g0 * acc[ai][bj][m][0], t1 + g1 * acc[ai][bj][m][1]); } }
     } else if (E.kind == EK_BF16) {
 #pragma unroll
@@ -238,7 +239,7 @@
 #pragma unroll
                 for (int bj = 0; bj < 2; ++bj) { const int col = u.pn * BM + bj * HALF + cin;
                     f32x4 q0, q1; unpack8(*(const GAS u32x4*)(E.q + (size_t)row * DM + col), q0, q1);
-                    const f32x4 r0 = *(const GAS f32x4*)(E.of32 + (size_t)row * DM + col), r1 = *(const GAS f32x4*)(E.of32 + (size_t)row * DM + col + 4);
+                    f32x4 r0, r1; unpack8(*(const GAS u32x4*)(E.res_bf + (size_t)row * DM + col), r0, r1);
                     f32x4 h0, h1;
 #pragma unroll
                     for (int j = 0; j < 4; ++j) { h0[j] = r0[j] + sigm_f(acc[ai][bj][m][0][j] * r) * q0[j]; h1[j] = r1[j] + sigm_f(acc[ai][bj][m][1][j] * r) * q1[j]; }
@@ -252,26 +253,27 @@
 
 __device__ __forceinline__ void epi_seg(const Epi& E, int row, int col, f32x4 v0, f32x4 v1, int lane) {
     if (E.kind == EK_RES) {
-        const float* rp = ((row < MP) ? E.res_p + (size_t)row * DM : E.res_s + (size_t)(row - MP) * DM) + col;
-        const f32x4 h0 = *(const GAS f32x4*)rp + v0 * E.coef, h1 = *(const GAS f32x4*)(rp + 4) + v1 * E.coef;
-        *(GAS f32x4*)(E.of32 + (size_t)row * DM + col) = h0; *(GAS f32x4*)(E.of32 + (size_t)row * DM + col + 4) = h1;
+        f32x4 r0, r1;
+        if (E.res_p) { const float* rp = ((row < MP) ? E.res_p + (size_t)row * DM : E.res_s + (size_t)(row - MP) * DM) + col; r0 = *(const GAS f32x4*)rp; r1 = *(const GAS f32x4*)(rp + 4); }
+        else unpack8(*(const GAS u32x4*)(E.res_bf + (size_t)row * DM + col), r0, r1);
+        const f32x4 h0 = r0 + v0 * E.coef, h1 = r1 + v1 * E.coef;
         *(GAS u32x4*)(E.obf + (size_t)row * DM + col) = pack8(h0, h1);
         float ss = (h0[0] * h0[0] + h0[1] * h0[1]) + (h0[2] * h0[2] + h0[3] * h0[3]) + (h1[0] * h1[0] + h1[1] * h1[1]) + (h1[2] * h1[2] + h1[3] * h1[3]);
         ss += __shfl_xor(ss, 1); ss += __shfl_xor(ss, 2); ss += __shfl_xor(ss, 4);
         if ((lane & 7) == 0) *(GAS float*)(E.stats_out + (size_t)row * 16 + (col >> 6)) = ss;
     } else if (E.kind == EK_T1) {
         f32x4 g0, g1; unpack8(*(const GAS u32x4*)(E.gates + (size_t)row * (2 * DM) + col), g0, g1);
-        *(GAS f32x4*)(E.of32 + (size_t)row * DM + col) = g0 * v0; *(GAS f32x4*)(E.of32 + (size_t)row * DM + col + 4) = g1 * v1;
+        *(GAS u32x4*)(E.obf + (size_t)row * DM + col) = pack8(g0 * v0, g1 * v1);
     } else if (E.kind == EK_MERGE) {
         f32x4 g0, g1; unpack8(*(const GAS u32x4*)(E.gates + (size_t)row * (2 * DM) + DM + col), g0, g1);
-        const f32x4 t0 = *(const GAS f32x4*)(E.res_p + (size_t)row * DM + col), t1 = *(const GAS f32x4*)(E.res_p + (size_t)row * DM + col + 4);
+        f32x4 t0, t1; unpack8(*(const GAS u32x4*)(E.res_bf + (size_t)row * DM + col), t0, t1);
         *(GAS u32x4*)(E.obf + (size_t)row * DM + col) = pack8(t0 + g0 * v0, t1 + g1 * v1);
     } else if (E.kind == EK_BF16) {
         *(GAS u32x4*)(E.obf + (size_t)row * E.ldo + col) = pack8(v0, v1);
     } else if (E.kind == EK_PLE) {
         const float r = row_rs(E.stats_in, row);
         f32x4 q0, q1; unpack8(*(const GAS u32x4*)(E.q + (size_t)row * DM + col), q0, q1);
-        const f32x4 r0 = *(const GAS f32x4*)(E.of32 + (size_t)row * DM + col), r1 = *(const GAS f32x4*)(E.of32 + (size_t)row * DM + col + 4);
+        f32x4 r0, r1; unpack8(*(const GAS u32x4*)(E.res_bf + (size_t)row * DM + col), r0, r1);
         f32x4 h0, h1;
 #pragma unroll
         for (int j = 0; j < 4; ++j) { h0[j] = r0[j] + sigm_f(v0[j] * r) * q0[j]; h1[j] = r1[j] + sigm_f(v1[j] * r) * q1[j]; }
@@ -281,55 +283,65 @@
         if ((lane & 7) == 0) *(GAS float*)(E.stats_out + (size_t)row * 16 + (col >> 6)) = ss;
     }
 }
+__device__ __forceinline__ void small_tile_sum(LAS unsigned char* lds, const bf16_t* A, int lda, const bf16_t* Bt, int K, int r0, int c0, f32x4& v0, f32x4& v1) {
+    const int tid = threadIdx.x, wid = __builtin_amdgcn_readfirstlane(tid >> 6), lane = tid & 63, ql = lane & 15, gq = lane >> 4;
+    f32x4 acc[4][4];
+#pragma unroll
+    for (int m = 0; m < 4; ++m)
+#pragma unroll
+        for (int n = 0; n < 4; ++n) acc[m][n] = (f32x4){0.f, 0.f, 0.f, 0.f};
+    const bf16_t* const ap = A + (size_t)(r0 + ql) * lda + 8 * gq + 32 * wid;
+    const bf16_t* const bp = Bt + (size_t)(c0 + ql) * K + 8 * gq + 32 * wid;
+    const int nst = (K / 32 - wid + 7) / 8;
+    bf16x8 af[4][4], bf[4][4];
+#pragma unroll
+    for (int u = 0; u < 4; ++u) if (u < nst) {
+#pragma unroll
+        for (int m = 0; m < 4; ++m) { af[u][m] = *(const GAS bf16x8*)(ap + (size_t)(16 * m) * lda + 256 * u); bf[u][m] = *(const GAS bf16x8*)(bp + (size_t)(16 * m) * K + 256 * u); } }
+    for (int i = 0; i < nst; i += 4) {
+#pragma unroll
+        for (int u = 0; u < 4; ++u) if (i + u < nst) {
+#pragma unroll
+            for (int m = 0; m < 4; ++m)
+#pragma unroll
+                for (int n = 0; n < 4; ++n) acc[m][n] = __builtin_amdgcn_mfma_f32_16x16x32_bf16(bf[u][n], af[u][m], acc[m][n], 0, 0, 0);
+            if (i + u + 4 < nst) {
+#pragma unroll
+                for (int m = 0; m < 4; ++m) { af[u][m] = *(const GAS bf16x8*)(ap + (size_t)(16 * m) * lda + 256 * (i + u + 4)); bf[u][m] = *(const GAS bf16x8*)(bp + (size_t)(16 * m) * K + 256 * (i + u + 4)); } }
+        }
+    }
+    LAS f32x4* const slab = (LAS f32x4*)(lds + wid * 16384);
+#pragma unroll
+    for (int m = 0; m < 4; ++m)
+#pragma unroll
+        for (int n = 0; n < 4; ++n) slab[(16 * m + ql) * 16 + ((4 * n + gq) ^ ql)] = acc[m][n];
+    __syncthreads();
+    const int rr = 8 * wid + (lane >> 3), ch0 = 2 * (lane & 7);
+    v0 = (f32x4){0.f, 0.f, 0.f, 0.f}; v1 = v0;
+#pragma unroll
+    for (int s8 = 0; s8 < 8; ++s8) { const LAS f32x4* sl = (const LAS f32x4*)(lds + s8 * 16384) + rr * 16; v0 += sl[ch0 ^ (rr & 15)]; v1 += sl[(ch0 + 1) ^ (rr & 15)]; }
+    __syncthreads();
+}
 __device__ __forceinline__ void gemm_small(LAS unsigned char* lds, const Gemm g, const Epi& E, int row_base, int nrows, int G, int c) {
-    const int tid = threadIdx.x, wid = __builtin_amdgcn_readfirstlane(tid >> 6), lane = tid & 63, ql = lane & 15, gq = lane >> 4;
-    const int K = g.K, nkt = K / 64, ntn = g.N / 64, ntiles = (nrows / 64) * ntn;
+    const int tid = threadIdx.x, wid = __builtin_amdgcn_readfirstlane(tid >> 6), lane = tid & 63;
+    const int ntn = g.N / 64, ntiles = (nrows / 64) * ntn;
     for (int v = c; v < ntiles; v += G) {
         const int r0 = row_base + 64 * (v / ntn), c0 = 64 * (v % ntn);
-        f32x4 acc[4][4];
-#pragma unroll
-        for (int m = 0; m < 4; ++m)
-#pragma unroll
-            for (int n = 0; n < 4; ++n) acc[m][n] = (f32x4){0.f, 0.f, 0.f, 0.f};
-        const bf16_t* const ap = g.A + (size_t)(r0 + ql) * g.lda + 8 * gq;
-        const bf16_t* const bp = g.Bt + (size_t)(c0 + ql) * K + 8 * gq;
-        bf16x8 af[4][2], bf[4][2];
-        if (wid < nkt) {
-#pragma unroll
-            for (int m = 0; m < 4; ++m)
-#pragma unroll
-                for (int ks = 0; ks < 2; ++ks) { af[m][ks] = *(const GAS bf16x8*)(ap + (size_t)(16 * m) * g.lda + 64 * wid + 32 * ks); bf[m][ks] = *(const GAS bf16x8*)(bp + (size_t)(16 * m) * K + 64 * wid + 32 * ks); }
-        }
-        for (int kt = wid; kt < nkt; kt += 8) {
-            bf16x8 an[4][2], bn[4][2];
-            const int kn = (kt + 8 < nkt) ? kt + 8 : kt;
-#pragma unroll
-            for (int m = 0; m < 4; ++m)
-#pragma unroll
-                for (int ks = 0; ks < 2; ++ks) { an[m][ks] = *(const GAS bf16x8*)(ap + (size_t)(16 * m) * g.lda + 64 * kn + 32 * ks); bn[m][ks] = *(const GAS bf16x8*)(bp + (size_t)(16 * m) * K + 64 * kn + 32 * ks); }
-#pragma unroll
-            for (int ks = 0; ks < 2; ++ks)
-#pragma unroll
-                for (int m = 0; m < 4; ++m)
-#pragma unroll
-                    for (int n = 0; n < 4; ++n) acc[m][n] = __builtin_amdgcn_mfma_f32_16x16x32_bf16(bf[n][ks], af[m][ks], acc[m][n], 0, 0, 0);
-#pragma unroll
-            for (int m = 0; m < 4; ++m)
-#pragma unroll
-                for (int ks = 0; ks < 2; ++ks) { af[m][ks] = an[m][ks]; bf[m][ks] = bn[m][ks]; }
-        }
-        LAS f32x4* const slab = (LAS f32x4*)(lds + wid * 16384);
-#pragma unroll
-        for (int m = 0; m < 4; ++m)
-#pragma unroll
-            for (int n = 0; n < 4; ++n) slab[(16 * m + ql) * 16 + ((4 * n + gq) ^ ql)] = acc[m][n];
-        __syncthreads();
-        const int rr = 8 * wid + (lane >> 3), ch0 = 2 * (lane & 7);
-        f32x4 v0 = (f32x4){0.f, 0.f, 0.f, 0.f}, v1 = v0;
-#pragma unroll
-        for (int s8 = 0; s8 < 8; ++s8) { const LAS f32x4* sl = (const LAS f32x4*)(lds + s8 * 16384) + rr * 16; v0 += sl[ch0 ^ (rr & 15)]; v1 += sl[(ch0 + 1) ^ (rr & 15)]; }
-        epi_seg(E, r0 + rr, c0 + 8 * (lane & 7), v0, v1, lane);
-        __syncthreads();
+        f32x4 v0, v1; small_tile_sum(lds, g.A, g.lda, g.Bt, g.K, r0, c0, v0, v1);
+        epi_seg(E, r0 + 8 * wid + (lane >> 3), c0 + 8 * (lane & 7), v0, v1, lane);
+    }
+}
+struct Gemm2 { const bf16_t* A1; const bf16_t* B1; const bf16_t* A2; const bf16_t* B2; int K1, lda1, K2, lda2, N; };
+__device__ __forceinline__ void gemm_small2(LAS unsigned char* lds, const Gemm2 g, const bf16_t* gates, bf16_t* out, int row_base, int nrows, int G, int c) {
+    const int tid = threadIdx.x, wid = __builtin_amdgcn_readfirstlane(tid >> 6), lane = tid & 63;
+    const int ntn = g.N / 64, ntiles = (nrows / 64) * ntn;
+    for (int v = c; v < ntiles; v += G) {
+        const int r0 = row_base + 64 * (v / ntn), c0 = 64 * (v % ntn), row = r0 + 8 * wid + (lane >> 3), col = c0 + 8 * (lane & 7);
+        f32x4 a0, a1, b0, b1;
+        small_tile_sum(lds, g.A1, g.lda1, g.B1, g.K1, r0, c0, a0, a1);
+        small_tile_sum(lds, g.A2, g.lda2, g.B2, g.K2, r0, c0, b0, b1);
+        f32x4 g00, g01, g10, g11; unpack8(*(const GAS u32x4*)(gates + (size_t)row * (2 * DM) + col), g00, g01); unpack8(*(const GAS u32x4*)(gates + (size_t)row * (2 * DM) + DM + col), g10, g11);
+        *(GAS u32x4*)(out + (size_t)row * DM + col) = pack8(g00 * a0 + g10 * b0, g01 * a1 + g11 * b1);
     }
 }
 
@@ -419,6 +431,112 @@
 #undef PG8_BAR
 #undef PG8_SCHED
 }
+
+__device__ __forceinline__ void gemm_phase2(LAS unsigned char* lds, const Gemm2 g, const StaticOrder& S, const bf16_t* gates, bf16_t* out) {
+    const int tid = threadIdx.x, wid = __builtin_amdgcn_readfirstlane(tid >> 6), lane = tid & 63, wr = wid >> 2, wc = wid & 3, fr = lane & 15, fq = lane >> 4;
+    const int nt1 = g.K1 / BK, nt = nt1 + g.K2 / BK;
+    int sR[2], sRb[2], sC[2];
+#pragma unroll
+    for (int i = 0; i < 2; ++i) { int R, C; stage_rc(tid * 16 + i * 8192, R, C); sR[i] = R; sRb[i] = (R & ~31) + perm32(R & 31); sC[i] = C; }
+    const size_t kstep = (size_t)(BK * 2);
+    const size_t hB1 = (size_t)HALF * g.K1 * 2, hA1 = (size_t)HALF * g.lda1 * 2, hB2 = (size_t)HALF * g.K2 * 2, hA2 = (size_t)HALF * g.lda2 * 2;
+    const unsigned ldsw = (unsigned)wid * 1024u;
+    const int aoff = lds_byte(wr * 64 + fr, fq * 8), boff = lds_byte(wc * 32 + fr, fq * 8);
+#define PG8_SA(b, h) (((b) * 2 + (h)) * HTB)
+#define PG8_SB(b, h) ((4 + (b) * 2 + (h)) * HTB)
+#define PG8_STAGE_T(bufoff, isA, h, T) do { const int T_ = (T); const bool nx_ = T_ >= nt; const int Tl_ = nx_ ? T_ - nt : T_; const bool s2_ = !nx_ && Tl_ >= nt1; \
+        const char* base_ = (isA) ? (s2_ ? cA2 + (size_t)(Tl_ - nt1) * kstep + (h) * hA2 : (nx_ ? nA1 : cA1) + (size_t)Tl_ * kstep + (h) * hA1) \
+                                  : (s2_ ? cB2 + (size_t)(Tl_ - nt1) * kstep + (h) * hB2 : (nx_ ? nB1 : cB1) + (size_t)Tl_ * kstep + (h) * hB1); \
+        const int ld_ = (isA) ? (s2_ ? g.lda2 : g.lda1) : (s2_ ? g.K2 : g.K1); \
+        _Pragma("unroll") for (int _i = 0; _i < 2; ++_i) { const unsigned vo_ = (unsigned)(((isA) ? sR[_i] : sRb[_i]) * ld_ + sC[_i]) * 2u; \
+            __builtin_amdgcn_global_load_lds((const unsigned*)(base_ + vo_), (LAS unsigned*)(lds + (bufoff) + ldsw + _i * 8192), 16, 0, 0); } } while (0)
+#define PG8_LDA(dst, b, h) do { _Pragma("unroll") for (int m = 0; m < 4; ++m) _Pragma("unroll") for (int k = 0; k < 2; ++k) dst[m][k] = *(const LAS bf16x8*)(lds + PG8_SA(b, h) + aoff + m * 2048 + k * 1024); } while (0)
+#define PG8_LDB(dst, b, h) do { _Pragma("unroll") for (int n = 0; n < 2; ++n) _Pragma("unroll") for (int k = 0; k < 2; ++k) dst[n][k] = *(const LAS bf16x8*)(lds + PG8_SB(b, h) + boff + n * 2048 + k * 1024); } while (0)
+#define PG8_MMA(ai, bj, At, Bt) do { __builtin_amdgcn_s_setprio(1); _Pragma("unroll") for (int m = 0; m < 4; ++m) _Pragma("unroll") for (int n = 0; n < 2; ++n) _Pragma("unroll") for (int k = 0; k < 2; ++k) \
+        acc[ai][bj][m][n] = __builtin_amdgcn_mfma_f32_16x16x32_bf16(Bt[n][k], At[m][k], acc[ai][bj][m][n], 0, 0, 0); __builtin_amdgcn_s_setprio(0); } while (0)
+#define PG8_WAIT_V(n) asm volatile("s_waitcnt vmcnt(" #n ")" ::: "memory")
+#define PG8_WAIT_L(n) asm volatile("s_waitcnt lgkmcnt(" #n ")" ::: "memory")
+#define PG8_BAR __builtin_amdgcn_s_barrier()
+#define PG8_SCHED __builtin_amdgcn_sched_barrier(0)
+    Unit cur, nxt; int ui = 0;
+    if (!S.next(0, cur)) return;
+    f32x4 acc[2][2][4][2];
+#pragma unroll
+    for (int a = 0; a < 2; ++a)
+#pragma unroll
+        for (int b = 0; b < 2; ++b)
+#pragma unroll
+            for (int m = 0; m < 4; ++m)
+#pragma unroll
+                for (int n = 0; n < 2; ++n) acc[a][b][m][n] = (f32x4){0.f, 0.f, 0.f, 0.f};
+    bf16x8 At[4][2], B0[2][2], B1[2][2];
+    const char* cA1 = (const char*)g.A1 + (size_t)cur.pm * 2 * hA1; const char* cB1 = (const char*)g.B1 + (size_t)cur.pn * 2 * hB1;
+    const char* cA2 = (const char*)g.A2 + (size_t)cur.pm * 2 * hA2; const char* cB2 = (const char*)g.B2 + (size_t)cur.pn * 2 * hB2;
+    const char* nA1 = cA1; const char* nB1 = cB1;
+    PG8_STAGE_T(PG8_SB(0, 0), false, 0, 0); PG8_STAGE_T(PG8_SB(0, 1), false, 1, 0); PG8_STAGE_T(PG8_SA(0, 0), true, 0, 0); PG8_STAGE_T(PG8_SA(0, 1), true, 1, 0);
+    if (wr == 1) PG8_BAR;
+    PG8_WAIT_V(2); PG8_BAR;
+    PG8_STAGE_T(PG8_SB(1, 0), false, 0, 1); PG8_STAGE_T(PG8_SA(1, 0), true, 0, 1); PG8_STAGE_T(PG8_SB(1, 1), false, 1, 1);
+    PG8_WAIT_V(6); PG8_BAR;
+    for (;;) {
+        const bool has_next = S.next(ui + 1, nxt);
+        nA1 = has_next ? (const char*)g.A1 + (size_t)nxt.pm * 2 * hA1 : cA1; nB1 = has_next ? (const char*)g.B1 + (size_t)nxt.pn * 2 * hB1 : cB1;
+        const int rowb = cur.pm * BM + wr * 64 + fr, colb = cur.pn * BM + wc * 32 + 8 * fq;
+        for (int t = 0; t < nt; t += 2) {
+            if (t == nt1) {
+#pragma unroll
+                for (int ai = 0; ai < 2; ++ai)
+#pragma unroll
+                    for (int m = 0; m < 4; ++m) { const bf16_t* gp = gates + (size_t)(rowb + ai * HALF + m * 16) * (2 * DM) + colb;
+#pragma unroll
+                        for (int bj = 0; bj < 2; ++bj) { f32x4 g00, g01, g10, g11; unpack8(*(const GAS u32x4*)(gp + bj * HALF), g00, g01); unpack8(*(const GAS u32x4*)(gp + DM + bj * HALF), g10, g11);
+#pragma unroll
+                            for (int j = 0; j < 4; ++j) { acc[ai][bj][m][0][j] *= g00[j] * __builtin_amdgcn_rcpf(fmaxf(g10[j], 1e-6f)); acc[ai][bj][m][1][j] *= g01[j] * __builtin_amdgcn_rcpf(fmaxf(g11[j], 1e-6f)); } } }
+            }
+            PG8_LDB(B0, 0, 0); PG8_LDB(B1, 0, 1); PG8_SCHED; PG8_LDA(At, 0, 0); PG8_STAGE_T(PG8_SA(1, 1), true, 1, t + 1);
+            PG8_WAIT_V(8); PG8_WAIT_L(0); PG8_BAR; PG8_MMA(0, 0, At, B0); PG8_MMA(0, 1, At, B1); PG8_BAR; PG8_SCHED;
+            PG8_LDA(At, 0, 1); PG8_STAGE_T(PG8_SB(0, 0), false, 0, t + 2); PG8_STAGE_T(PG8_SB(0, 1), false, 1, t + 2); PG8_STAGE_T(PG8_SA(0, 0), true, 0, t + 2);
+            PG8_WAIT_V(8); PG8_WAIT_L(0); PG8_BAR; PG8_MMA(1, 0, At, B0); PG8_MMA(1, 1, At, B1); PG8_BAR; PG8_SCHED;
+            PG8_LDB(B0, 1, 0); PG8_LDB(B1, 1, 1); PG8_SCHED; PG8_LDA(At, 1, 0); PG8_STAGE_T(PG8_SA(0, 1), true, 1, t + 2);
+            PG8_WAIT_V(8); PG8_WAIT_L(0); PG8_BAR; PG8_MMA(0, 0, At, B0); PG8_MMA(0, 1, At, B1); PG8_BAR; PG8_SCHED;
+            PG8_LDA(At, 1, 1); PG8_STAGE_T(PG8_SB(1, 0), false, 0, t + 3); PG8_STAGE_T(PG8_SB(1, 1), false, 1, t + 3); PG8_STAGE_T(PG8_SA(1, 0), true, 0, t + 3);
+            PG8_WAIT_V(8); PG8_WAIT_L(0); PG8_BAR; PG8_MMA(1, 0, At, B0); PG8_MMA(1, 1, At, B1); PG8_BAR; PG8_SCHED;
+        }
+        if (wr == 0) PG8_BAR;
+#pragma unroll
+        for (int ai = 0; ai < 2; ++ai)
+#pragma unroll
+            for (int m = 0; m < 4; ++m) { const size_t row = (size_t)(rowb + ai * HALF + m * 16);
+#pragma unroll
+                for (int bj = 0; bj < 2; ++bj) { f32x4 g10, g11; unpack8(*(const GAS u32x4*)(gates + row * (2 * DM) + DM + colb + bj * HALF), g10, g11);
+#pragma unroll
+                    for (int j = 0; j < 4; ++j) { g10[j] = fmaxf(g10[j], 1e-6f); g11[j] = fmaxf(g11[j], 1e-6f); }
+                    *(GAS u32x4*)(out + row * DM + colb + bj * HALF) = pack8(acc[ai][bj][m][0] * g10, acc[ai][bj][m][1] * g11); } }
+        if (!has_next) break;
+#pragma unroll
+        for (int a = 0; a < 2; ++a)
+#pragma unroll
+            for (int b = 0; b < 2; ++b)
+#pragma unroll
+                for (int m = 0; m < 4; ++m)
+#pragma unroll
+                    for (int n = 0; n < 2; ++n) acc[a][b][m][n] = (f32x4){0.f, 0.f, 0.f, 0.f};
+        cur = nxt; cA1 = nA1; cB1 = nB1; cA2 = (const char*)g.A2 + (size_t)cur.pm * 2 * hA2; cB2 = (const char*)g.B2 + (size_t)cur.pn * 2 * hB2; ++ui;
+        if (wr == 1) PG8_BAR;
+    }
+    PG8_WAIT_V(0);
+    PG8_BAR;
+#undef PG8_SA
+#undef PG8_SB
+#undef PG8_STAGE_T
+#undef PG8_LDA
+#undef PG8_LDB
+#undef PG8_MMA
+#undef PG8_WAIT_V
+#undef PG8_WAIT_L
+#undef PG8_BAR
+#undef PG8_SCHED
+}
 }
 
 #define XB_TMO      128
@@ -557,13 +675,15 @@
     const v4i16_t a = __builtin_amdgcn_ds_read_tr16_b64_v4i16((LAS v4i16_t*)p0), b = __builtin_amdgcn_ds_read_tr16_b64_v4i16((LAS v4i16_t*)p1);
     return (bf16x8){a[0], a[1], a[2], a[3], b[0], b[1], b[2], b[3]};
 }
-__device__ __forceinline__ void ssd_tables(Frame& F, size_t row0, int g) {
+__device__ __forceinline__ void ssd_tables_load(Frame& F, size_t row0, int g, float& d0, float& d1) {
+    if (F.wave < 4) { const float* const DT = (const float*)(F.ws + WS_DT); const int head = g * HPG + F.wave;
+        d0 = *(const GAS float*)(DT + (row0 + 2 * F.lane) * 32 + head); d1 = *(const GAS float*)(DT + (row0 + 2 * F.lane + 1) * 32 + head); }
+}
+__device__ __forceinline__ void ssd_tables_compute(Frame& F, int g, float d0, float d1) {
     LAS float* const acs = (LAS float*)(F.lds + TAB_ACS); LAS float* const dtl = (LAS float*)(F.lds + TAB_DT); LAS float* const sdec = (LAS float*)(F.lds + TAB_SD);
-    const float* const DT = (const float*)(F.ws + WS_DT);
     if (F.wave < 4) {
         const int r = F.wave, lane = F.lane, head = g * HPG + r;
         const float Ah = -__expf(*(const GAS float*)(F.in[I_ALOG] + head));
-        const float d0 = *(const GAS float*)(DT + (row0 + 2 * lane) * 32 + head), d1 = *(const GAS float*)(DT + (row0 + 2 * lane + 1) * 32 + head);
         const float a0 = d0 * Ah, a1 = d1 * Ah, loc = a0 + a1;
         float inc = loc;
 #pragma unroll
@@ -576,31 +696,37 @@
     { const int s = F.tid >> 2, r = F.tid & 3; sdec[s * 4 + r] = __expf(acs[127 * 4 + r] - acs[s * 4 + r]) * dtl[s * 4 + r]; }
     __syncthreads();
 }
-__device__ __forceinline__ void ssd_fill_conv(Frame& F, size_t row0, int b, int c, int g) {
-    const int t = F.tid;
-    int kind, cc, run;
-    if (t < 256) { kind = 0; cc = t & 31; run = t >> 5; } else if (t < 384) { kind = 1; cc = (t - 256) & 15; run = (t - 256) >> 4; } else { kind = 2; cc = (t - 384) & 15; run = (t - 384) >> 4; }
-    const int gch = (kind == 0 ? g * 256 : (kind == 1 ? DI + g * DSTATE : DI + NG * DSTATE + g * DSTATE)) + 8 * cc;
-    bf16_t* const XBC = (bf16_t*)(F.ws + WS_XBC); const bf16_t* const HALO = (const bf16_t*)(F.ws + WS_HALO);
+__device__ __forceinline__ void ssd_tables(Frame& F, size_t row0, int g) { float d0 = 0.f, d1 = 0.f; ssd_tables_load(F, row0, g, d0, d1); ssd_tables_compute(F, g, d0, d1); }
+struct ConvMap { int kind, cc, run, gch; };
+__device__ __forceinline__ ConvMap ssd_conv_map(int t, int g) {
+    ConvMap m;
+    if (t < 256) { m.kind = 0; m.cc = t & 31; m.run = t >> 5; } else if (t < 384) { m.kind = 1; m.cc = (t - 256) & 15; m.run = (t - 256) >> 4; } else { m.kind = 2; m.cc = (t - 384) & 15; m.run = (t - 384) >> 4; }
+    m.gch = (m.kind == 0 ? g * 256 : (m.kind == 1 ? DI + g * DSTATE : DI + NG * DSTATE + g * DSTATE)) + 8 * m.cc;
+    return m;
+}
+__device__ __forceinline__ void ssd_conv_load(Frame& F, size_t row0, int b, int c, int g, u32x4 (&raw)[19]) {
+    const ConvMap m = ssd_conv_map(F.tid, g);
+    const bf16_t* const XBC = (const bf16_t*)(F.ws + WS_XBC); const bf16_t* const HALO = (const bf16_t*)(F.ws + WS_HALO);
+#pragma unroll
+    for (int i = 0; i < 19; ++i) {
+        if (i < 3 && m.run == 0) { if (c == 0) raw[i] = (u32x4){0u, 0u, 0u, 0u}; else raw[i] = *(const GAS u32x4*)(HALO + ((((size_t)b * 16 + c) * 3 + i) * CD) + m.gch); }
+        else raw[i] = *(const GAS u32x4*)(XBC + (row0 + 16 * m.run + i - 3) * CD + m.gch); }
+}
+__device__ __forceinline__ void ssd_conv_store(Frame& F, size_t row0, int g, const u32x4 (&raw)[19]) {
+    const ConvMap m = ssd_conv_map(F.tid, g);
+    bf16_t* const XBC = (bf16_t*)(F.ws + WS_XBC);
     const float* const convw = F.in[I_CONVW]; const float* const convb = F.in[I_CONVB];
-    u32x4 raw[19];
-#pragma unroll
-    for (int i = 0; i < 19; ++i) {
-        if (i < 3 && run == 0) { if (c == 0) raw[i] = (u32x4){0u, 0u, 0u, 0u}; else raw[i] = *(const GAS u32x4*)(HALO + ((((size_t)b * 16 + c) * 3 + i) * CD) + gch); }
-        else raw[i] = *(const GAS u32x4*)(XBC + (row0 + 16 * run + i - 3) * CD + gch); }
     float cw[4][8], cb[8];
 #pragma unroll
-    for (int k = 0; k < 4; ++k) { const f32x4 a = *(const GAS f32x4*)(convw + (size_t)k * CD + gch), b_ = *(const GAS f32x4*)(convw + (size_t)k * CD + gch + 4);
+    for (int k = 0; k < 4; ++k) { const f32x4 a = *(const GAS f32x4*)(convw + (size_t)k * CD + m.gch), b_ = *(const GAS f32x4*)(convw + (size_t)k * CD + m.gch + 4);
         cw[k][0] = a.x; cw[k][1] = a.y; cw[k][2] = a.z; cw[k][3] = a.w; cw[k][4] = b_.x; cw[k][5] = b_.y; cw[k][6] = b_.z; cw[k][7] = b_.w; }
-    { const f32x4 a = *(const GAS f32x4*)(convb + gch), b_ = *(const GAS f32x4*)(convb + gch + 4); cb[0] = a.x; cb[1] = a.y; cb[2] = a.z; cb[3] = a.w; cb[4] = b_.x; cb[5] = b_.y; cb[6] = b_.z; cb[7] = b_.w; }
-    asm volatile("s_waitcnt vmcnt(0)" ::: "memory");
-    __syncthreads();
-    LAS unsigned char* const img = F.lds + (kind == 0 ? IMG_X + (cc >> 4) * 32768 : IMG_B);
+    { const f32x4 a = *(const GAS f32x4*)(convb + m.gch), b_ = *(const GAS f32x4*)(convb + m.gch + 4); cb[0] = a.x; cb[1] = a.y; cb[2] = a.z; cb[3] = a.w; cb[4] = b_.x; cb[5] = b_.y; cb[6] = b_.z; cb[7] = b_.w; }
+    LAS unsigned char* const img = F.lds + (m.kind == 0 ? IMG_X + (m.cc >> 4) * 32768 : IMG_B);
     const LAS float* const sdec = (const LAS float*)(F.lds + TAB_SD);
-    const int chl = cc & 15, hr = cc >> 3;
+    const int chl = m.cc & 15, hr = m.cc >> 3;
 #pragma unroll
     for (int i = 0; i < 16; ++i) {
-        const int s = 16 * run + i;
+        const int s = 16 * m.run + i;
         float o[8];
 #pragma unroll
         for (int j2 = 0; j2 < 4; ++j2) {
@@ -610,64 +736,74 @@
             o[2 * j2] = silu_f(lo); o[2 * j2 + 1] = silu_f(hi);
         }
         u32x4 pk; pk.x = cvt_pk_bf16(o[0], o[1]); pk.y = cvt_pk_bf16(o[2], o[3]); pk.z = cvt_pk_bf16(o[4], o[5]); pk.w = cvt_pk_bf16(o[6], o[7]);
-        *(GAS u32x4*)(XBC + (row0 + s) * CD + gch) = pk;
-        if (kind == 0) { const float sc = sdec[s * 4 + hr];
+        *(GAS u32x4*)(XBC + (row0 + s) * CD + m.gch) = pk;
+        if (m.kind == 0) { const float sc = sdec[s * 4 + hr];
             pk.x = cvt_pk_bf16(o[0] * sc, o[1] * sc); pk.y = cvt_pk_bf16(o[2] * sc, o[3] * sc); pk.z = cvt_pk_bf16(o[4] * sc, o[5] * sc); pk.w = cvt_pk_bf16(o[6] * sc, o[7] * sc); }
-        if (kind != 2) *(LAS u32x4*)(img + img_off<false>(s, chl)) = pk;
-    }
-}
-__device__ __forceinline__ void ssd_fill_copy(Frame& F, size_t row0, int g) {
-    const int t = F.tid;
-    int kind, cc, run;
-    if (t < 256) { kind = 0; cc = t & 31; run = t >> 5; } else if (t < 384) { kind = 1; cc = (t - 256) & 15; run = (t - 256) >> 4; } else { kind = 2; cc = (t - 384) & 15; run = (t - 384) >> 4; }
-    const int gch = (kind == 0 ? g * 256 : (kind == 1 ? DI + g * DSTATE : DI + NG * DSTATE + g * DSTATE)) + 8 * cc;
+        if (m.kind != 2) *(LAS u32x4*)(img + img_off<false>(s, chl)) = pk;
+    }
+}
+__device__ __forceinline__ void ssd_copy_load(Frame& F, size_t row0, int g, u32x4 (&raw)[16]) {
+    const ConvMap m = ssd_conv_map(F.tid, g);
     const bf16_t* const XBC = (const bf16_t*)(F.ws + WS_XBC);
-    u32x4 raw[16];
-#pragma unroll
-    for (int i = 0; i < 16; ++i) raw[i] = *(const GAS u32x4*)(XBC + (row0 + 16 * run + i) * CD + gch);
-    LAS unsigned char* const img = F.lds + (kind == 0 ? IMG_X + (cc >> 4) * 32768 : (kind == 1 ? IMG_B : IMG_C));
-    const int chl = cc & 15;
-#pragma unroll
-    for (int i = 0; i < 16; ++i) { const int s = 16 * run + i; *(LAS u32x4*)(img + (kind == 0 ? img_off<true>(s, chl) : img_off<false>(s, chl))) = raw[i]; }
+#pragma unroll
+    for (int i = 0; i < 16; ++i) raw[i] = *(const GAS u32x4*)(XBC + (row0 + 16 * m.run + i) * CD + m.gch);
+}
+__device__ __forceinline__ void ssd_copy_store(Frame& F, int g, const u32x4 (&raw)[16]) {
+    const ConvMap m = ssd_conv_map(F.tid, g);
+    LAS unsigned char* const img = F.lds + (m.kind == 0 ? IMG_X + (m.cc >> 4) * 32768 : (m.kind == 1 ? IMG_B : IMG_C));
+    const int chl = m.cc & 15;
+#pragma unroll
+    for (int i = 0; i < 16; ++i) { const int s = 16 * m.run + i; *(LAS u32x4*)(img + (m.kind == 0 ? img_off<true>(s, chl) : img_off<false>(s, chl))) = raw[i]; }
 }
 __device__ __forceinline__ void ssd_states_phase(Frame& F) {
     bf16_t* const ST = (bf16_t*)(F.ws + WS_HPREV);
     float* const CDEC = (float*)(F.ws + WS_CDEC);
     const int w = F.wave, lane = F.lane, ql = lane & 15, gq = lane >> 4, qq = ql >> 2, pp = ql & 3, r = w >> 1, nh = w & 1;
-    for (int it = F.vcu; it < BATCH * NCHUNK * NG; it += F.G) {
+    int sbo[4][2], sxo[4][2];
+#pragma unroll
+    for (int f = 0; f < 4; ++f) { const int colb = 64 * nh + 16 * f + 4 * pp, colx = 64 * (r & 1) + 16 * f + 4 * pp;
+#pragma unroll
+        for (int t4 = 0; t4 < 2; ++t4) { sbo[f][t4] = img_off<false>(8 * gq + qq + 4 * t4, colb >> 3) + 2 * (colb & 7); sxo[f][t4] = img_off<false>(8 * gq + qq + 4 * t4, colx >> 3) + 2 * (colx & 7); } }
+    u32x4 raw[19]; float d0 = 0.f, d1 = 0.f;
+    constexpr int NIT = BATCH * NCHUNK * NG;
+    if (F.vcu < NIT) { const int it = F.vcu, g = it & 7, c = (it >> 3) & (NCHUNK - 1), b = it >> 7; const size_t row0 = (size_t)b * SEQ + (size_t)c * 128;
+        ssd_conv_load(F, row0, b, c, g, raw); ssd_tables_load(F, row0, g, d0, d1); }
+    for (int it = F.vcu; it < NIT; it += F.G) {
         const int g = it & 7, c = (it >> 3) & (NCHUNK - 1), b = it >> 7;
         const size_t row0 = (size_t)b * SEQ + (size_t)c * 128;
-        ssd_tables(F, row0, g);
-        ssd_fill_conv(F, row0, b, c, g);
+        asm volatile("s_waitcnt vmcnt(0)" ::: "memory");
+        ssd_tables_compute(F, g, d0, d1);
+        ssd_conv_store(F, row0, g, raw);
         __syncthreads();
-        f32x4 acc[4][4];
-#pragma unroll
-        for (int i = 0; i < 4; ++i)
-#pragma unroll
-            for (int j = 0; j < 4; ++j) acc[i][j] = (f32x4){0.f, 0.f, 0.f, 0.f};
-        const LAS unsigned char* const bimg = F.lds + IMG_B; const LAS unsigned char* const ximg = F.lds + IMG_X + (r >> 1) * 32768;
-#pragma unroll
-        for (int ks = 0; ks < 4; ++ks) {
-            bf16x8 af[4], xf[4];
-            const int rw0 = 32 * ks + 8 * gq + qq;
-#pragma unroll
-            for (int nf = 0; nf < 4; ++nf) { const int col = 64 * nh + 16 * nf + 4 * pp;
-                af[nf] = tr_pair(bimg + img_off<false>(rw0, col >> 3) + 2 * (col & 7), bimg + img_off<false>(rw0 + 4, col >> 3) + 2 * (col & 7)); }
-#pragma unroll
-            for (int pf = 0; pf < 4; ++pf) { const int col = 64 * (r & 1) + 16 * pf + 4 * pp;
-                xf[pf] = tr_pair(ximg + img_off<false>(rw0, col >> 3) + 2 * (col & 7), ximg + img_off<false>(rw0 + 4, col >> 3) + 2 * (col & 7)); }
-#pragma unroll
-            for (int nf = 0; nf < 4; ++nf)
-#pragma unroll
-                for (int pf = 0; pf < 4; ++pf) acc[nf][pf] = __builtin_amdgcn_mfma_f32_16x16x32_bf16(af[nf], xf[pf], acc[nf][pf], 0, 0, 0);
-        }
+        if (it + F.G < NIT) { const int it2 = it + F.G, g2 = it2 & 7, c2 = (it2 >> 3) & (NCHUNK - 1), b2 = it2 >> 7; const size_t row2 = (size_t)b2 * SEQ + (size_t)c2 * 128;
+            ssd_conv_load(F, row2, b2, c2, g2, raw); ssd_tables_load(F, row2, g2, d0, d1); }
         const int head = g * HPG + r;
         bf16_t* const stp = ST + ((((size_t)b * NCHUNK + c) * NH + head) * HD) * DSTATE;
 #pragma unroll
-        for (int pf = 0; pf < 4; ++pf)
-#pragma unroll
-            for (int nf = 0; nf < 4; ++nf) { u32x2 o; o.x = cvt_pk_bf16(acc[nf][pf][0], acc[nf][pf][1]); o.y = cvt_pk_bf16(acc[nf][pf][2], acc[nf][pf][3]);
-                *(GAS u32x2*)(stp + (size_t)(16 * pf + ql) * DSTATE + 64 * nh + 16 * nf + 4 * gq) = o; }
+        for (int nh2 = 0; nh2 < 2; ++nh2) {
+            f32x4 acc[2][4];
+#pragma unroll
+            for (int i = 0; i < 2; ++i)
+#pragma unroll
+                for (int j = 0; j < 4; ++j) acc[i][j] = (f32x4){0.f, 0.f, 0.f, 0.f};
+#pragma unroll
+            for (int ks = 0; ks < 4; ++ks) {
+                bf16x8 af[2], xf[4];
+#pragma unroll
+                for (int nf = 0; nf < 2; ++nf) { const LAS unsigned char* p = F.lds + IMG_B + sbo[2 * nh2 + nf][0] + 8192 * ks; const LAS unsigned char* p4 = F.lds + IMG_B + sbo[2 * nh2 + nf][1] + 8192 * ks; af[nf] = tr_pair(p, p4); }
+#pragma unroll
+                for (int pf = 0; pf < 4; ++pf) { const LAS unsigned char* p = F.lds + IMG_X + (r >> 1) * 32768 + sxo[pf][0] + 8192 * ks; const LAS unsigned char* p4 = F.lds + IMG_X + (r >> 1) * 32768 + sxo[pf][1] + 8192 * ks; xf[pf] = tr_pair(p, p4); }
+#pragma unroll
+                for (int nf = 0; nf < 2; ++nf)
+#pragma unroll
+                    for (int pf = 0; pf < 4; ++pf) acc[nf][pf] = __builtin_amdgcn_mfma_f32_16x16x32_bf16(af[nf], xf[pf], acc[nf][pf], 0, 0, 0);
+            }
+#pragma unroll
+            for (int pf = 0; pf < 4; ++pf)
+#pragma unroll
+                for (int nf = 0; nf < 2; ++nf) { u32x2 o; o.x = cvt_pk_bf16(acc[nf][pf][0], acc[nf][pf][1]); o.y = cvt_pk_bf16(acc[nf][pf][2], acc[nf][pf][3]);
+                    *(GAS u32x2*)(stp + (size_t)(16 * pf + ql) * DSTATE + 64 * nh + 32 * nh2 + 16 * nf + 4 * gq) = o; }
+        }
         if (F.tid < 4) { const LAS float* acs = (const LAS float*)(F.lds + TAB_ACS); *(GAS float*)(CDEC + ((size_t)b * NCHUNK + c) * NH + g * HPG + F.tid) = __expf(acs[127 * 4 + F.tid]); }
         __syncthreads();
     }
@@ -703,12 +839,18 @@
     for (int rr = 0; rr < 2; ++rr)
 #pragma unroll
         for (int pf = 0; pf < 4; ++pf) xbo[rr][pf] = IMG_X + img_off<true>(4 * gq + qq, 8 * rr + 2 * pf + (pp >> 1)) + 8 * (pp & 1);
-    for (int it = F.vcu; it < BATCH * NCHUNK * NG; it += F.G) {
+    u32x4 raw[16]; float d0 = 0.f, d1 = 0.f;
+    constexpr int NIT = BATCH * NCHUNK * NG;
+    if (F.vcu < NIT) { const int it = F.vcu, g = it & 7, c = (it >> 3) & (NCHUNK - 1), b = it >> 7; const size_t row0 = (size_t)b * SEQ + (size_t)c * 128;
+        ssd_copy_load(F, row0, g, raw); ssd_tables_load(F, row0, g, d0, d1); }
+    for (int it = F.vcu; it < NIT; it += F.G) {
         const int g = it & 7, c = (it >> 3) & (NCHUNK - 1), b = it >> 7;
         const size_t row0 = (size_t)b * SEQ + (size_t)c * 128;
-        ssd_tables(F, row0, g);
-        ssd_fill_copy(F, row0, g);
+        ssd_tables_compute(F, g, d0, d1);
+        ssd_copy_store(F, g, raw);
         __syncthreads();
+        if (it + F.G < NIT) { const int it2 = it + F.G, g2 = it2 & 7, c2 = (it2 >> 3) & (NCHUNK - 1), b2 = it2 >> 7; const size_t row2 = (size_t)b2 * SEQ + (size_t)c2 * 128;
+            ssd_copy_load(F, row2, g2, raw); ssd_tables_load(F, row2, g2, d0, d1); }
         bf16x8 cf[4];
 #pragma unroll
         for (int ks = 0; ks < 4; ++ks) cf[ks] = *(const LAS bf16x8*)(F.lds + cfo[ks]);
@@ -720,12 +862,6 @@
         for (int r = 0; r < 4; ++r) { aq[r] = acs[(q0 + ql) * 4 + r];
 #pragma unroll
             for (int pf = 0; pf < 4; ++pf) acc[r][pf] = (f32x4){0.f, 0.f, 0.f, 0.f}; }
-        u32x4 hreg[8];
-        if (c > 0) {
-            const u32x4* hsrc = (const u32x4*)(HP + ((((size_t)b * NCHUNK + c) * NH + g * HPG) * HD) * DSTATE) + F.tid;
-#pragma unroll
-            for (int i = 0; i < 8; ++i) hreg[i] = *(const GAS u32x4*)(hsrc + 512 * i);
-        }
 #pragma unroll
         for (int ks = 0; ks < 4; ++ks) if (2 * ks <= w) {
             f32x4 cb[2];
@@ -755,6 +891,12 @@
                     const bf16x8 xf = tr_pair(xb, xb + 4096);
                     acc[r][pf] = __builtin_amdgcn_mfma_f32_16x16x32_bf16(xf, wf, acc[r][pf], 0, 0, 0); }
             }
+        }
+        u32x4 hreg[8];
+        if (c > 0) {
+            const u32x4* hsrc = (const u32x4*)(HP + ((((size_t)b * NCHUNK + c) * NH + g * HPG) * HD) * DSTATE) + F.tid;
+#pragma unroll
+            for (int i = 0; i < 8; ++i) hreg[i] = *(const GAS u32x4*)(hsrc + 512 * i);
         }
         if (c > 0) {
             __syncthreads();
@@ -893,7 +1035,7 @@
     }
 }
 __device__ __forceinline__ void pool_phase(Frame& F) {
-    const bf16_t* const V = (const bf16_t*)(F.ws + WS_V); bf16_t* const PO = (bf16_t*)(F.ws + WS_POOLED);
+    const bf16_t* const V = (const bf16_t*)(F.ws + WS_V); bf16_t* const PO = (bf16_t*)(F.out + O_Y);
     const float* const sp = F.in[I_POOL];
     const int gt = F.vcu * NTHREADS + F.tid, NT = F.G * NTHREADS;
     for (int e = gt; e < (MP / 16) * 128; e += NT) {
@@ -938,7 +1080,7 @@
     }
 }
 
-constexpr int NPHASES = 15;
+constexpr int NPHASES = 13;
 struct Args { const float* in[30]; float* out; unsigned char* ws; int ph_lo, ph_hi, li, pad; };
 __global__ void __launch_bounds__(NTHREADS, 2) mk_fwd(Args args) {
     extern __shared__ __attribute__((aligned(16))) unsigned char lds[];
@@ -956,7 +1098,7 @@
     XcdBarrier bar; bar.bar = (unsigned*)(F.ctl + CW_BAR); bar.x = 0; bar.st = nullptr;
     if (hi - lo > 1) bar = xcd_barrier_post((unsigned*)(F.ctl + CW_BAR), F.MISC + 8);
 #ifndef PHMASK
-#define PHMASK 0x7fff
+#define PHMASK 0x1fff
 #endif
 #define IN(k) (((PHMASK >> (k)) & 1) && lo <= (k) && (k) < hi)
 #define SEAM(k) do { if (IN(k) && IN((k) + 1)) xcd_barrier(bar); } while (0)
@@ -965,7 +1107,7 @@
 
     bf16_t* const XB = (bf16_t*)(F.ws + WS_XB); bf16_t* const HB = (bf16_t*)(F.ws + WS_HB); bf16_t* const ACT = (bf16_t*)(F.ws + WS_ACT);
     bf16_t* const Zb = (bf16_t*)(F.ws + WS_Z); bf16_t* const XBCb = (bf16_t*)(F.ws + WS_XBC); bf16_t* const Vb = (bf16_t*)(F.ws + WS_V); bf16_t* const GATES = (bf16_t*)(F.ws + WS_GATES);
-    bf16_t* const POOLED = (bf16_t*)(F.ws + WS_POOLED); bf16_t* const MERGED = (bf16_t*)(F.ws + WS_MERGED); bf16_t* const Qb = (bf16_t*)(F.ws + WS_Q); bf16_t* const PB = (bf16_t*)(F.ws + WS_PB);
+    bf16_t* const POOLED = (bf16_t*)(F.out + O_Y); bf16_t* const MERGED = (bf16_t*)(F.ws + WS_MERGED); bf16_t* const Qb = (bf16_t*)(F.ws + WS_Q); bf16_t* const PB = (bf16_t*)(F.ws + WS_PB);
     float* const T1 = (float*)(F.ws + WS_T1); float* const stA = (float*)(F.ws + WS_STATS_A); float* const stB = (float*)(F.ws + WS_STATS_B); float* const DTb = (float*)(F.ws + WS_DT);
     float* const H = F.out + O_Y;
     pg8::StaticOrder S;
@@ -981,7 +1123,7 @@
     } PH_END(1)
     PH_BEGIN(2) {
         pg8::Gemm g{ACT, (const bf16_t*)(F.ws + WS_WD1), M, DM, DFF, DFF, 0}; S.init(MP, DM, F.G, (int)blockIdx.x);
-        pg8::Epi E{}; E.kind = pg8::EK_RES; E.coef = 0.5f; E.res_p = F.in[I_XP]; E.res_s = F.in[I_XS]; E.of32 = H; E.obf = HB; E.stats_out = stB;
+        pg8::Epi E{}; E.kind = pg8::EK_RES; E.coef = 0.5f; E.res_p = F.in[I_XP]; E.res_s = F.in[I_XS]; E.obf = HB; E.stats_out = stB;
         pg8::gemm_phase(F.lds, g, S, E);
         pg8::gemm_small(F.lds, g, E, MP, MS, F.G, (int)blockIdx.x);
     } PH_END(2)
@@ -992,50 +1134,43 @@
         pg8::gemm_phase(F.lds, g, S, E);
     } PH_END(3)
     PH_BEGIN(4) { ssd_states_phase(F); pool_phase(F); } PH_END(4)
-    PH_BEGIN(5) { ssd_scan_phase(F); } PH_END(5)
+    PH_BEGIN(5) { ssd_scan_phase(F);
+
+        pg8::Gemm g{PB, (const bf16_t*)(F.ws + WS_WPLE), M, DM, PLE, PLE, 0}; S.init(MP, DM, F.G, (int)blockIdx.x);
+        pg8::Epi E{}; E.kind = pg8::EK_BF16; E.obf = Qb; E.ldo = DM;
+        pg8::gemm_phase(F.lds, g, S, E);
+        pg8::gemm_small(F.lds, g, E, MP, MS, F.G, (int)blockIdx.x);
+        } PH_END(5)
     PH_BEGIN(6) { ssd_out_phase(F); ssd_seq_phase(F); } PH_END(6)
     PH_BEGIN(7) {
-        pg8::Gemm g{Zb, (const bf16_t*)(F.ws + WS_WSSO), M, DM, DI, DI, 0}; S.init(MP, DM, F.G, (int)blockIdx.x);
-        pg8::Epi E{}; E.kind = pg8::EK_T1; E.gates = GATES; E.of32 = T1;
-        pg8::gemm_phase(F.lds, g, S, E);
-        pg8::gemm_small(F.lds, g, E, MP, MS, F.G, (int)blockIdx.x);
+        pg8::Gemm2 g{Zb, (const bf16_t*)(F.ws + WS_WSSO), POOLED, (const bf16_t*)(F.ws + WS_W2), DI, DI, DM, DM, DM}; S.init(MP, DM, F.G, (int)blockIdx.x);
+        pg8::gemm_phase2(F.lds, g, S, GATES, MERGED);
+        pg8::gemm_small2(F.lds, g, GATES, MERGED, MP, MS, F.G, (int)blockIdx.x);
     } PH_END(7)
     PH_BEGIN(8) {
-        pg8::Gemm g{POOLED, (const bf16_t*)(F.ws + WS_W2), M, DM, DM, DM, 0}; S.init(MP, DM, F.G, (int)blockIdx.x);
-        pg8::Epi E{}; E.kind = pg8::EK_MERGE; E.gates = GATES; E.res_p = T1; E.obf = MERGED;
+        pg8::Gemm g{MERGED, (const bf16_t*)(F.ws + WS_WO), M, DM, DM, DM, 0}; S.init(MP, DM, F.G, (int)blockIdx.x);
+        pg8::Epi E{}; E.kind = pg8::EK_RES; E.coef = 1.0f; E.res_bf = HB; E.obf = HB; E.stats_out = stA;
         pg8::gemm_phase(F.lds, g, S, E);
         pg8::gemm_small(F.lds, g, E, MP, MS, F.G, (int)blockIdx.x);
     } PH_END(8)
     PH_BEGIN(9) {
-        pg8::Gemm g{MERGED, (const bf16_t*)(F.ws + WS_WO), M, DM, DM, DM, 0}; S.init(MP, DM, F.G, (int)blockIdx.x);
-        pg8::Epi E{}; E.kind = pg8::EK_RES; E.coef = 1.0f; E.res_p = H; E.res_s = H + (size_t)MP * DM; E.of32 = H; E.obf = HB; E.stats_out = stA;
-        pg8::gemm_phase(F.lds, g, S, E);
-        pg8::gemm_small(F.lds, g, E, MP, MS, F.G, (int)blockIdx.x);
-    } PH_END(9)
-    PH_BEGIN(10) {
         pg8::Gemm g{HB, (const bf16_t*)(F.ws + WS_WGU2), M, 2 * DFF, DM, DM, 0}; S.init(M, 2 * DFF, F.G, (int)blockIdx.x);
         pg8::Epi E{}; E.kind = pg8::EK_GU; E.stats_in = stA; E.obf = ACT; E.ldo = DFF;
         pg8::gemm_phase(F.lds, g, S, E);
+    } PH_END(9)
+    PH_BEGIN(10) {
+        pg8::Gemm g{ACT, (const bf16_t*)(F.ws + WS_WD2), M, DM, DFF, DFF, 0}; S.init(MP, DM, F.G, (int)blockIdx.x);
+        pg8::Epi E{}; E.kind = pg8::EK_RES; E.coef = 0.5f; E.res_bf = HB; E.obf = HB; E.stats_out = stB;
+        pg8::gemm_phase(F.lds, g, S, E);
+        pg8::gemm_small(F.lds, g, E, MP, MS, F.G, (int)blockIdx.x);
     } PH_END(10)
     PH_BEGIN(11) {
-        pg8::Gemm g{ACT, (const bf16_t*)(F.ws + WS_WD2), M, DM, DFF, DFF, 0}; S.init(MP, DM, F.G, (int)blockIdx.x);
-        pg8::Epi E{}; E.kind = pg8::EK_RES; E.coef = 0.5f; E.res_p = H; E.res_s = H + (size_t)MP * DM; E.of32 = H; E.obf = HB; E.stats_out = stB;
+        pg8::Gemm g{HB, (const bf16_t*)(F.ws + WS_WPG), M, DM, DM, DM, 0}; S.init(MP, DM, F.G, (int)blockIdx.x);
+        pg8::Epi E{}; E.kind = pg8::EK_PLE; E.stats_in = stB; E.q = Qb; E.res_bf = HB; E.of32 = H; E.stats_out = stA;
         pg8::gemm_phase(F.lds, g, S, E);
         pg8::gemm_small(F.lds, g, E, MP, MS, F.G, (int)blockIdx.x);
     } PH_END(11)
-    PH_BEGIN(12) {
-        pg8::Gemm g{PB, (const bf16_t*)(F.ws + WS_WPLE), M, DM, PLE, PLE, 0}; S.init(MP, DM, F.G, (int)blockIdx.x);
-        pg8::Epi E{}; E.kind = pg8::EK_BF16; E.obf = Qb; E.ldo = DM;
-        pg8::gemm_phase(F.lds, g, S, E);
-        pg8::gemm_small(F.lds, g, E, MP, MS, F.G, (int)blockIdx.x);
-    } PH_END(12)
-    PH_BEGIN(13) {
-        pg8::Gemm g{HB, (const bf16_t*)(F.ws + WS_WPG), M, DM, DM, DM, 0}; S.init(MP, DM, F.G, (int)blockIdx.x);
-        pg8::Epi E{}; E.kind = pg8::EK_PLE; E.stats_in = stB; E.q = Qb; E.of32 = H; E.stats_out = stA;
-        pg8::gemm_phase(F.lds, g, S, E);
-        pg8::gemm_small(F.lds, g, E, MP, MS, F.G, (int)blockIdx.x);
-    } PH_END(13)
-    PH_BEGIN(14) { final_phase(F); } PH_END(14)
+    PH_BEGIN(12) { final_phase(F); } PH_END(12)
 #undef IN
 #undef SEAM
 #undef PH_BEGIN
```
